# Optimization experiments

Hardware: AMD Instinct MI355X
Metric: run time of the kernel (lower is better)

Reference implementation:

```python
"""Hybrid bidirectional encoder trunk: 4 interleaved residual layers.

Layer i uses token mixer (i mod 3) alone, each followed by a dense SwiGLU FFN:
  mixer 0 (A): FNet Fourier mixing, Re(2-D DFT over (positions, 128-channel group)) per
               channel group, then a linear map
  mixer 1 (B): bidirectional S5 diagonal complex state-space layer (16-channel groups,
               64 complex states per group, ZOH, associative scan per direction),
               Re(C h) + D*x, GELU, GLU
  mixer 2 (C): LongNet-style dilated sliding-window attention with three head groups
               (window, dilation) = (128,1), (512,4), (2048,16), centred windows,
               QK-norm, shared T5 relative-position bias, groups merged by softmax
               denominators
Pattern for DEPTH=4: A, B, C, A.

Inputs : x (BATCH, SEQ, D_MODEL) float32 plus all parameters (see setup_inputs).
Output : (BATCH, SEQ, D_MODEL).
"""
import math
import jax, jax.numpy as jnp
from jax import lax
import numpy as np

D_MODEL = 1024
BATCH = 8
SEQ = 2048
DEPTH = 4

N_MIXERS = 3
EPS = 1e-6
D_FF = -(-8 * D_MODEL // (3 * 256)) * 256
FOURIER_GROUP = 128
N_FOURIER_GROUPS = D_MODEL // FOURIER_GROUP
S5_GROUP = 16
S5_GROUPS = D_MODEL // S5_GROUP
S5_STATE = 64
S5_DT_MIN = 1e-3
S5_DT_MAX = 1e-1
HEAD_DIM = 64
HEADS_PER_GROUP = D_MODEL // HEAD_DIM
DILATED_GROUPS = ((128, 1), (512, 4), (2048, 16))
N_ATTN_GROUPS = len(DILATED_GROUPS)
N_ATTN_HEADS = N_ATTN_GROUPS * HEADS_PER_GROUP
QKV_WIDTH = N_ATTN_GROUPS * 3 * HEADS_PER_GROUP * HEAD_DIM
ATTN_OUT = HEADS_PER_GROUP * HEAD_DIM
NUM_BUCKETS = 32
MAX_DISTANCE = 1024
N_LAYERS_A = (DEPTH + 2) // 3
N_LAYERS_B = (DEPTH + 1) // 3
N_LAYERS_C = DEPTH // 3


def rms_norm(x, g):
    xf = x.astype(jnp.float32)
    y = xf * lax.rsqrt(jnp.mean(xf * xf, axis=-1, keepdims=True) + EPS)
    return (y * g.astype(jnp.float32)).astype(x.dtype)


def swiglu(h, w_gate_up, w_down):
    gate, up = jnp.split(h @ w_gate_up, 2, axis=-1)
    return (jax.nn.silu(gate) * up) @ w_down


def fourier_mixer(h, w_out):
    b, s, d = h.shape
    hg = h.astype(jnp.float32).reshape(b, s, N_FOURIER_GROUPS, FOURIER_GROUP)
    f = jnp.fft.fft2(hg, axes=(1, 3), norm="ortho").real
    return f.reshape(b, s, d).astype(h.dtype) @ w_out


def _s5_direction(u, lam_re, lam_im, log_dt, b_re, b_im, c_re, c_im, reverse):
    f32 = jnp.float32
    lam = lax.complex(lam_re.astype(f32), lam_im.astype(f32))
    dt = jnp.exp(log_dt.astype(f32))[:, None]
    lam_bar = jnp.exp(lam * dt)
    b_bar = ((lam_bar - 1.0) / lam)[..., None] * lax.complex(b_re.astype(f32), b_im.astype(f32))
    bu = lax.complex(jnp.einsum('bsgp,gnp->bsgn', u, b_bar.real),
                     jnp.einsum('bsgp,gnp->bsgn', u, b_bar.imag))
    a = jnp.broadcast_to(lam_bar, bu.shape)

    def combine(e1, e2):
        a1, x1 = e1
        a2, x2 = e2
        return a1 * a2, a2 * x1 + x2

    _, hs = lax.associative_scan(combine, (a, bu), axis=1, reverse=reverse)
    c = lax.complex(c_re.astype(f32), c_im.astype(f32))
    return jnp.einsum('gpn,bsgn->bsgp', c, hs).real


def s5_mixer(h, lam_re, lam_im, log_dt, b_re, b_im, c_re, c_im, d_skip, w_glu):
    b, s, d = h.shape
    hf = h.astype(jnp.float32)
    u = hf.reshape(b, s, S5_GROUPS, S5_GROUP)
    y_fwd = _s5_direction(u, lam_re[0], lam_im[0], log_dt[0], b_re[0], b_im[0], c_re[0], c_im[0], False)
    y_bwd = _s5_direction(u, lam_re[1], lam_im[1], log_dt[1], b_re[1], b_im[1], c_re[1], c_im[1], True)
    y = (y_fwd + y_bwd).reshape(b, s, d) + d_skip.astype(jnp.float32) * hf
    g = jax.nn.gelu(y).astype(h.dtype)
    val, gate = jnp.split(g @ w_glu, 2, axis=-1)
    return val * jax.nn.sigmoid(gate)


def t5_bucket(rel):
    half = NUM_BUCKETS // 2
    max_exact = half // 2
    n = np.abs(rel)
    sign = (rel > 0).astype(np.int32) * half
    large = max_exact + (np.log(np.maximum(n, 1) / max_exact) / math.log(MAX_DISTANCE / max_exact)
                         * (half - max_exact)).astype(np.int32)
    large = np.minimum(large, half - 1)
    return (sign + np.where(n < max_exact, n, large)).astype(np.int32)


def head_rms_norm(t, g):
    tf = t.astype(jnp.float32)
    y = tf * lax.rsqrt(jnp.mean(tf * tf, axis=-1, keepdims=True) + EPS)
    return (y * g.astype(jnp.float32)).astype(t.dtype)


def dilated_group_attention(q, k, v, bias_g, dil, n_side):
    """Each query attends to keys at offsets j*dil, |j| <= n_side (itself included).
    Keys are gathered by stride: positions are split into `dil` residue classes, and
    inside each class the pattern is a banded window handled with blocks of n_side.
    q,k,v: (B,S,H,E); bias_g: (NUM_BUCKETS,H). Returns out (B,S,H,E), lse (B,S,H)."""
    bsz, s, nh, e = q.shape
    seg = s // dil
    blk = n_side
    nb = -(-seg // blk)
    segp = nb * blk

    def res(t):
        return t.reshape(bsz, seg, dil, nh, e).transpose(0, 2, 1, 3, 4)

    qb = jnp.pad(res(q), ((0, 0), (0, 0), (0, segp - seg), (0, 0), (0, 0))).reshape(bsz, dil, nb, blk, nh, e)

    def kv_blocks(t):
        tp = jnp.pad(res(t), ((0, 0), (0, 0), (blk, segp - seg + blk), (0, 0), (0, 0)))
        tp = tp.reshape(bsz, dil, nb + 2, blk, nh, e)
        return jnp.concatenate([tp[:, :, :-2], tp[:, :, 1:-1], tp[:, :, 2:]], axis=3)

    kb = kv_blocks(k)
    vb = kv_blocks(v)
    qi = np.arange(blk)[:, None]
    ki = np.arange(3 * blk)[None, :]
    off = ki - blk - qi
    band = np.abs(off) <= n_side
    key_idx = np.arange(nb)[:, None] * blk + np.arange(3 * blk)[None, :] - blk
    in_range = (key_idx >= 0) & (key_idx < seg)
    allowed = band[None] & in_range[:, None, :]
    buckets = t5_bucket(off * dil)
    bias = jnp.transpose(bias_g.astype(jnp.float32)[buckets], (2, 0, 1))

    sc = jnp.einsum('brnqhe,brnkhe->brnhqk', qb, kb, preferred_element_type=jnp.float32) * (e ** -0.5)
    sc = jnp.where(allowed[None, None, :, None], sc + bias, -1e30)
    m = jnp.max(sc, axis=-1, keepdims=True)
    p = jnp.exp(sc - m)
    den = jnp.sum(p, axis=-1, keepdims=True)
    o = jnp.einsum('brnhqk,brnkhe->brnqhe', (p / den).astype(v.dtype), vb)
    lse = (m + jnp.log(den))[..., 0]
    o = o.reshape(bsz, dil, segp, nh, e)[:, :, :seg].transpose(0, 2, 1, 3, 4).reshape(bsz, s, nh, e)
    lse = lse.transpose(0, 1, 2, 4, 3).reshape(bsz, dil, segp, nh)[:, :, :seg]
    lse = lse.transpose(0, 2, 1, 3).reshape(bsz, s, nh)
    return o, lse


def dilated_attention_mixer(h, w_qkv, q_gain, k_gain, w_o, rel_bias):
    b, s, d = h.shape
    qkv = (h @ w_qkv).reshape(b, s, N_ATTN_GROUPS, 3, HEADS_PER_GROUP, HEAD_DIM)
    outs = []
    lses = []
    for g, (window, dil) in enumerate(DILATED_GROUPS):
        q = head_rms_norm(qkv[:, :, g, 0], q_gain[g])
        k = head_rms_norm(qkv[:, :, g, 1], k_gain[g])
        v = qkv[:, :, g, 2]
        bias_g = rel_bias[:, g * HEADS_PER_GROUP:(g + 1) * HEADS_PER_GROUP]
        o, l = dilated_group_attention(q, k, v, bias_g, dil, (window // 2) // dil)
        outs.append(o)
        lses.append(l)
    wts = jax.nn.softmax(jnp.stack(lses, axis=0), axis=0)
    o = jnp.einsum('gbsh,gbshe->bshe', wts, jnp.stack(outs, axis=0).astype(jnp.float32))
    return o.reshape(b, s, ATTN_OUT).astype(h.dtype) @ w_o


def setup_inputs(seed: int = 0) -> dict:
    key = jax.random.key(seed)
    ks = jax.random.split(key, 24)
    f32 = jnp.float32
    d = D_MODEL

    def nrm(k, shape, scale):
        return jax.random.normal(k, shape, f32) * scale

    s5_shape = (N_LAYERS_B, 2, S5_GROUPS, S5_STATE)
    n_idx = jnp.arange(S5_STATE, dtype=f32)
    return {
        "x": nrm(ks[0], (BATCH, SEQ, d), 1.0),
        "norm_mix_g": 1.0 + nrm(ks[1], (DEPTH, d), 0.1),
        "norm_ffn_g": 1.0 + nrm(ks[2], (DEPTH, d), 0.1),
        "fnet_w_out": nrm(ks[3], (N_LAYERS_A, d, d), d ** -0.5),
        "s5_lambda_re": -0.5 + nrm(ks[4], s5_shape, 0.01),
        "s5_lambda_im": math.pi * n_idx + nrm(ks[5], s5_shape, 0.01),
        "s5_log_dt": jax.random.uniform(ks[6], (N_LAYERS_B, 2, S5_GROUPS), f32,
                                        math.log(S5_DT_MIN), math.log(S5_DT_MAX)),
        "s5_b_re": nrm(ks[7], (N_LAYERS_B, 2, S5_GROUPS, S5_STATE, S5_GROUP), (2 * S5_GROUP) ** -0.5),
        "s5_b_im": nrm(ks[8], (N_LAYERS_B, 2, S5_GROUPS, S5_STATE, S5_GROUP), (2 * S5_GROUP) ** -0.5),
        "s5_c_re": nrm(ks[9], (N_LAYERS_B, 2, S5_GROUPS, S5_GROUP, S5_STATE), S5_STATE ** -0.5),
        "s5_c_im": nrm(ks[10], (N_LAYERS_B, 2, S5_GROUPS, S5_GROUP, S5_STATE), S5_STATE ** -0.5),
        "s5_d": nrm(ks[11], (N_LAYERS_B, d), 1.0),
        "s5_w_glu": nrm(ks[12], (N_LAYERS_B, d, 2 * d), d ** -0.5),
        "attn_w_qkv": nrm(ks[13], (N_LAYERS_C, d, QKV_WIDTH), d ** -0.5),
        "attn_q_gain": 1.0 + nrm(ks[14], (N_LAYERS_C, N_ATTN_GROUPS, HEAD_DIM), 0.1),
        "attn_k_gain": 1.0 + nrm(ks[15], (N_LAYERS_C, N_ATTN_GROUPS, HEAD_DIM), 0.1),
        "attn_w_o": nrm(ks[16], (N_LAYERS_C, ATTN_OUT, d), ATTN_OUT ** -0.5),
        "rel_bias": nrm(ks[17], (NUM_BUCKETS, N_ATTN_HEADS), 0.5),
        "ffn_w_gate_up": nrm(ks[18], (DEPTH, d, 2 * D_FF), d ** -0.5),
        "ffn_w_down": nrm(ks[19], (DEPTH, D_FF, d), D_FF ** -0.5),
    }


def reference(x, norm_mix_g, norm_ffn_g, fnet_w_out, s5_lambda_re, s5_lambda_im, s5_log_dt,
              s5_b_re, s5_b_im, s5_c_re, s5_c_im, s5_d, s5_w_glu, attn_w_qkv, attn_q_gain,
              attn_k_gain, attn_w_o, rel_bias, ffn_w_gate_up, ffn_w_down):
    counts = [0, 0, 0]
    for i in range(DEPTH):
        kind = i % N_MIXERS
        j = counts[kind]
        counts[kind] += 1
        h = rms_norm(x, norm_mix_g[i])
        if kind == 0:
            mix = fourier_mixer(h, fnet_w_out[j])
        elif kind == 1:
            mix = s5_mixer(h, s5_lambda_re[j], s5_lambda_im[j], s5_log_dt[j], s5_b_re[j], s5_b_im[j],
                           s5_c_re[j], s5_c_im[j], s5_d[j], s5_w_glu[j])
        else:
            mix = dilated_attention_mixer(h, attn_w_qkv[j], attn_q_gain[j], attn_k_gain[j],
                                          attn_w_o[j], rel_bias)
        x = x + mix.astype(x.dtype)
        h = rms_norm(x, norm_ffn_g[i])
        x = x + swiglu(h, ffn_w_gate_up[i], ffn_w_down[i]).astype(x.dtype)
    return x
```

## Files before the change

kernel.hip:

```cpp
#include <hip/hip_runtime.h>
#include <cstdio>
#include <cstdint>

#define LAS __attribute__((address_space(3)))
#define GAS __attribute__((address_space(1)))
typedef unsigned short bf16_t;
typedef short bf16x8 __attribute__((ext_vector_type(8)));
typedef float f32x4 __attribute__((ext_vector_type(4)));
typedef float f32x2 __attribute__((ext_vector_type(2)));
typedef float f32x16 __attribute__((ext_vector_type(16)));
typedef unsigned u32x4 __attribute__((ext_vector_type(4)));
typedef unsigned u32x2 __attribute__((ext_vector_type(2)));
typedef GAS unsigned gu32;

constexpr int BATCH = 8, SEQ = 2048, DM = 1024, MTOK = BATCH * SEQ, DFF = 2816, DEPTH = 4;
constexpr float EPS = 1e-6f;
constexpr float LOG2E = 1.4426950408889634f;

__device__ __forceinline__ unsigned f2bf(float f) { unsigned u = __builtin_bit_cast(unsigned, f); return (u + 0x7fffu + ((u >> 16) & 1u)) >> 16; }
typedef __bf16 bf16x2_t __attribute__((ext_vector_type(2)));
__device__ __forceinline__ unsigned pk2(float lo, float hi) { const f32x2 v = {lo, hi}; return __builtin_bit_cast(unsigned, __builtin_convertvector(v, bf16x2_t)); }
__device__ __forceinline__ float bf2f(unsigned short h) { return __builtin_bit_cast(float, (unsigned)h << 16); }
__device__ __forceinline__ float bflo(unsigned w) { return __builtin_bit_cast(float, w << 16); }
__device__ __forceinline__ float bfhi(unsigned w) { return __builtin_bit_cast(float, w & 0xffff0000u); }
__device__ __forceinline__ float fast_rcp(float x) { return __builtin_amdgcn_rcpf(x); }
__device__ __forceinline__ float fast_exp2(float x) { return __builtin_amdgcn_exp2f(x); }
__device__ __forceinline__ float sigmoidf_(float x) { return fast_rcp(1.0f + fast_exp2(-LOG2E * x)); }
__device__ __forceinline__ float rstd_of(float ss) { return __builtin_amdgcn_rsqf(ss * (1.0f / DM) + EPS); }
template <int NS4> __device__ __forceinline__ float rstd_tok_u(const float* ssp, int tok) {
    const f32x4* p = (const f32x4*)(ssp + (size_t)tok * 32); f32x4 v[NS4];
#pragma unroll
    for (int i = 0; i < NS4; ++i) v[i] = p[i];
    float s = 0.f;
#pragma unroll
    for (int i = 0; i < NS4; ++i) s += (v[i][0] + v[i][1]) + (v[i][2] + v[i][3]);
    return rstd_of(s);
}
template <int NS4> __device__ __forceinline__ float rstd_tok_u64(const float* ssp, int tok) {
    const f32x4* p = (const f32x4*)(ssp + (size_t)tok * 64); f32x4 v[NS4];
#pragma unroll
    for (int i = 0; i < NS4; ++i) v[i] = p[i];
    float s = 0.f;
#pragma unroll
    for (int i = 0; i < NS4; ++i) s += (v[i][0] + v[i][1]) + (v[i][2] + v[i][3]);
    return rstd_of(s);
}
__device__ __forceinline__ float rstd_tok(const float* ssp, int tok, int ns4) { return ns4 == 16 ? rstd_tok_u64<16>(ssp, tok) : (ns4 == 8 ? rstd_tok_u<8>(ssp, tok) : rstd_tok_u<4>(ssp, tok)); }

namespace pg8 {
constexpr int BM = 256, BK = 64, HALF = 128, HTB = HALF * BK * 2  , STAGE_BYTES = 8 * HTB, NXCD = 8, WGM = 8;
__host__ __device__ __forceinline__ int lds_byte(int r, int c) { const int st = (r >> 4) * 2 + (c >> 5), rr = r & 15, cc = c & 31, ob = rr * 64 + cc * 2; return st * 1024 + (ob ^ (((ob >> 9) & 1) << 5)); }
__host__ __device__ __forceinline__ void stage_rc(int b, int& R, int& C) { const int st = b / 1024, sb = b % 1024, swz = sb ^ (((sb >> 9) & 1) << 5); R = (st >> 1) * 16 + swz / 64; C = (st & 1) * 32 + (swz % 64) / 2; }

struct Unit { int pm, pn; };
struct Geo {
    const char* A; const char* B; int K, nM, nN;
    unsigned rsA, rsB, hsA, hsB;
    size_t tsA, tsB;
    int modeA, modeB;
    int bsel;
    unsigned kwA;
    int dil;
    __device__ __forceinline__ size_t gather(int p) const {
        const int b = p >> 3, vin0 = (p & 7) * 256;
        const int tok0 = dil == 1 ? vin0 : (dil == 4 ? ((vin0 & 511) * 4 + (vin0 >> 9)) : (vin0 >> 7));
        return (size_t)(b * 2048 + tok0) * 2048u;
    }
    __device__ __forceinline__ size_t offA(const Unit& u) const { return (size_t)kwA * (unsigned)u.pn + (modeA == 2 ? (size_t)((u.pm >> 3) * 2048 + (u.pm & 7) * 8) * 2048u : (modeA ? gather(u.pm) : (size_t)u.pm * tsA)); }
    __device__ __forceinline__ size_t offB(const Unit& u) const { const int i = bsel ? (u.pm >> 2) : u.pn; return modeB ? gather(i) : (size_t)i * tsB; }
};
struct StaticOrder {
    int nM, nN, nwg, G, c;
    __device__ void init(int nM_, int nN_, int G_, int c_) { nM = nM_; nN = nN_; nwg = nM * nN; G = G_; c = c_; }
    __device__ bool next(int i, Unit& u) const {
        const long L = (long)i * G + c; if (L >= nwg) return false;
        int wgid = (int)L; { const int q = nwg / NXCD, r = nwg % NXCD, xcd = wgid % NXCD, off = wgid / NXCD; wgid = (xcd < r ? xcd * (q + 1) : r * (q + 1) + (xcd - r) * q) + off; }
        const int nig = WGM * nN, gid = wgid / nig, fm = gid * WGM, gsz = (nM - fm) < WGM ? (nM - fm) : WGM;
        u.pm = fm + ((wgid % nig) % gsz); u.pn = (wgid % nig) / gsz; return true;
    }
};

template <class Epi>
__device__ __forceinline__ void gemm_phase(LAS unsigned char* lds, const Geo g, const StaticOrder& S, const Epi& E) {
    int tid_ = threadIdx.x; asm volatile("" : "+v"(tid_));
    const int tid = tid_, wid = __builtin_amdgcn_readfirstlane(tid >> 6), lane = tid & 63, wr = wid >> 2, wc = wid & 3, fr = lane & 15, fq = lane >> 4;
    const int K = g.K, nt = K / BK;
    unsigned voffA[2], voffB[2];
#pragma unroll
    for (int i = 0; i < 2; ++i) { int R, C; stage_rc(tid * 16 + i * 8192, R, C); voffA[i] = (g.modeA == 2 ? (unsigned)((R & 31) * 64 + (R >> 5)) * 2048u : (unsigned)R * g.rsA) + (unsigned)C * 2u; voffB[i] = (unsigned)R * g.rsB + (unsigned)C * 2u; }
    const size_t kstep = (size_t)(BK * 2);
    const size_t hstepA = g.hsA, hstepB = g.hsB;
    const unsigned ldsw = (unsigned)wid * 1024u;
    const int aoff = lds_byte(wr * 64 + fr, fq * 8), boff = lds_byte(wc * 32 + fr, fq * 8);
#define PG8_SA(b, h) (((b) * 2 + (h)) * HTB)
#define PG8_SB(b, h) ((4 + (b) * 2 + (h)) * HTB)
#define PG8_STAGE(bufoff, gbase, voff) do { _Pragma("unroll") for (int _i = 0; _i < 2; ++_i) \
        __builtin_amdgcn_global_load_lds((const unsigned*)((const char*)(gbase) + (voff)[_i]), (LAS unsigned*)(lds + (bufoff) + ldsw + _i * 8192), 16, 0, 0); } while (0)
#define PG8_LDA(dst, b, h) do { _Pragma("unroll") for (int m = 0; m < 4; ++m) _Pragma("unroll") for (int k = 0; k < 2; ++k) dst[m][k] = *(const LAS bf16x8*)(lds + PG8_SA(b, h) + aoff + m * 2048 + k * 1024); } while (0)
#define PG8_LDB(dst, b, h) do { _Pragma("unroll") for (int n = 0; n < 2; ++n) _Pragma("unroll") for (int k = 0; k < 2; ++k) dst[n][k] = *(const LAS bf16x8*)(lds + PG8_SB(b, h) + boff + n * 2048 + k * 1024); } while (0)
#define PG8_MMA(ai, bj, At, Bt) do { __builtin_amdgcn_s_setprio(1); _Pragma("unroll") for (int m = 0; m < 4; ++m) _Pragma("unroll") for (int n = 0; n < 2; ++n) _Pragma("unroll") for (int k = 0; k < 2; ++k) \
        acc[ai][bj][m][n] = __builtin_amdgcn_mfma_f32_16x16x32_bf16(Bt[n][k], At[m][k], acc[ai][bj][m][n], 0, 0, 0); __builtin_amdgcn_s_setprio(0); } while (0)
#define PG8_WAIT_V(n) asm volatile("s_waitcnt vmcnt(" #n ")" ::: "memory")
#define PG8_WAIT_L(n) asm volatile("s_waitcnt lgkmcnt(" #n ")" ::: "memory")
#define PG8_BAR __builtin_amdgcn_s_barrier()
#define PG8_SCHED __builtin_amdgcn_sched_barrier(0)
    Unit cur, nxt; int ui = 0;
    if (!S.next(0, cur)) return;
    f32x4 acc[2][2][4][2];
#pragma unroll
    for (int a = 0; a < 2; ++a)
#pragma unroll
        for (int b = 0; b < 2; ++b)
#pragma unroll
            for (int m = 0; m < 4; ++m)
#pragma unroll
                for (int n = 0; n < 2; ++n) acc[a][b][m][n] = (f32x4){0.f, 0.f, 0.f, 0.f};
    bf16x8 At[4][2], B0[2][2], B1[2][2];
    const char* cA = g.A + g.offA(cur); const char* cB = g.B + g.offB(cur);
    PG8_STAGE(PG8_SB(0, 0), cB, voffB); PG8_STAGE(PG8_SB(0, 1), cB + hstepB, voffB); PG8_STAGE(PG8_SA(0, 0), cA, voffA); PG8_STAGE(PG8_SA(0, 1), cA + hstepA, voffA);
    E.pre(S);
    if (wr == 1) PG8_BAR;
    PG8_WAIT_V(2); PG8_BAR;
    PG8_STAGE(PG8_SB(1, 0), cB + kstep, voffB); PG8_STAGE(PG8_SA(1, 0), cA + kstep, voffA); PG8_STAGE(PG8_SB(1, 1), cB + hstepB + kstep, voffB);
    PG8_WAIT_V(6); PG8_BAR;
    for (;;) {
        const bool has_next = S.next(ui + 1, nxt);
        const char* nA = has_next ? g.A + g.offA(nxt) : cA; const char* nB = has_next ? g.B + g.offB(nxt) : cB;
        for (int t = 0; t < nt; t += 2) {
            const bool last = (t == nt - 2);
            const char* a1 = cA + (size_t)(t + 1) * kstep;
            const char* a2 = last ? nA : cA + (size_t)(t + 2) * kstep; const char* b2 = last ? nB : cB + (size_t)(t + 2) * kstep;
            const char* a3 = a2 + kstep; const char* b3 = b2 + kstep;
            PG8_LDB(B0, 0, 0); PG8_LDB(B1, 0, 1); PG8_SCHED; PG8_LDA(At, 0, 0); PG8_STAGE(PG8_SA(1, 1), a1 + hstepA, voffA);
            PG8_WAIT_V(8); PG8_WAIT_L(0); PG8_BAR; PG8_MMA(0, 0, At, B0); PG8_MMA(0, 1, At, B1); PG8_BAR; PG8_SCHED;
            PG8_LDA(At, 0, 1); PG8_STAGE(PG8_SB(0, 0), b2, voffB); PG8_STAGE(PG8_SB(0, 1), b2 + hstepB, voffB); PG8_STAGE(PG8_SA(0, 0), a2, voffA);
            PG8_WAIT_V(8); PG8_WAIT_L(0); PG8_BAR; PG8_MMA(1, 0, At, B0); PG8_MMA(1, 1, At, B1); PG8_BAR; PG8_SCHED;
            PG8_LDB(B0, 1, 0); PG8_LDB(B1, 1, 1); PG8_SCHED; PG8_LDA(At, 1, 0); PG8_STAGE(PG8_SA(0, 1), a2 + hstepA, voffA);
            PG8_WAIT_V(8); PG8_WAIT_L(0); PG8_BAR; PG8_MMA(0, 0, At, B0); PG8_MMA(0, 1, At, B1); PG8_BAR; PG8_SCHED;
            PG8_LDA(At, 1, 1); PG8_STAGE(PG8_SB(1, 0), b3, voffB); PG8_STAGE(PG8_SB(1, 1), b3 + hstepB, voffB); PG8_STAGE(PG8_SA(1, 0), a3, voffA);
            PG8_WAIT_V(8); PG8_WAIT_L(0); PG8_BAR; PG8_MMA(1, 0, At, B0); PG8_MMA(1, 1, At, B1); PG8_BAR; PG8_SCHED;
        }
        if (wr == 0) PG8_BAR;
        E(acc, cur, ui, wr, wc, fr, fq);
        if (!has_next) break;
#pragma unroll
        for (int a = 0; a < 2; ++a)
#pragma unroll
            for (int b = 0; b < 2; ++b)
#pragma unroll
                for (int m = 0; m < 4; ++m)
#pragma unroll
                    for (int n = 0; n < 2; ++n) acc[a][b][m][n] = (f32x4){0.f, 0.f, 0.f, 0.f};
        cur = nxt; cA = nA; cB = nB; ++ui;
        if (wr == 1) PG8_BAR;
    }
    PG8_WAIT_V(0);
    PG8_BAR;
#undef PG8_SA
#undef PG8_SB
#undef PG8_STAGE
#undef PG8_LDA
#undef PG8_LDB
#undef PG8_MMA
#undef PG8_WAIT_V
#undef PG8_WAIT_L
#undef PG8_BAR
#undef PG8_SCHED
}
}
namespace epi {
using pg8::Unit;
typedef const f32x4 (&AccRef)[2][2][4][2];

__device__ __forceinline__ int tokmap(int vin, int dil) {
    return dil == 1 ? vin : (dil == 4 ? ((vin & 511) * 4 + (vin >> 9)) : ((vin & 127) * 16 + (vin >> 7)));
}

struct ColScale {
    bf16_t* out; const float* ss; int ns4, mode, dil; LAS float* rl;
    __device__ __forceinline__ void operator()(AccRef acc, const Unit& u, int ui, int wr, int wc, int fr_, int fq_) const {
        int fr = fr_, fq = fq_; asm volatile("" : "+v"(fr), "+v"(fq));
        const int b = u.pn >> 3, cin0 = (u.pn & 7) * 256;
        f32x4 sc[2][2];
#pragma unroll
        for (int bj = 0; bj < 2; ++bj)
#pragma unroll
            for (int n = 0; n < 2; ++n) sc[bj][n] = *(const LAS f32x4*)(rl + ui * 256 + bj * 128 + wc * 32 + n * 16 + 4 * fq);
#pragma unroll
        for (int ai = 0; ai < 2; ++ai)
#pragma unroll
            for (int m = 0; m < 4; ++m) {
                const int row = u.pm * 256 + ai * 128 + wr * 64 + m * 16 + fr;
                bf16_t* rp;
                if (mode == 0) rp = out + ((size_t)(b * 1024 + (row & 1023)) * 4096 + (row >> 10) * 2048);
                else rp = out + (size_t)(b * 1024 + row) * 2048;
#pragma unroll
                for (int bj = 0; bj < 2; ++bj)
#pragma unroll
                    for (int n = 0; n < 2; ++n) {
                        const int cb = cin0 + wc * 32 + bj * 128 + n * 16;
                        const int c = mode == 0 ? cb + 4 * fq : cb + 8 * (fq & 1) + 4 * (fq >> 1);
                        const f32x4 v = acc[ai][bj][m][n] * sc[bj][n];
                        u32x2 w; w.x = pk2(v[0], v[1]); w.y = pk2(v[2], v[3]);
                        *(u32x2*)(rp + c) = w;
                    }
            }
    }
};

struct FnetStore {
    bf16_t* gt; const float* ss; int ns4; LAS float* rl;
    __device__ __forceinline__ void operator()(AccRef acc, const Unit& u, int ui, int wr, int wc, int fr_, int fq_) const {
        int fr = fr_, fq = fq_; asm volatile("" : "+v"(fr), "+v"(fq));
        const int b = u.pm >> 3, tb = (u.pm & 7) * 8;
#pragma unroll
        for (int ai = 0; ai < 2; ++ai)
#pragma unroll
            for (int m = 0; m < 4; ++m) {
                const int rl_ = ai * 128 + wr * 64 + m * 16 + fr, s2 = tb + (rl_ >> 5), cell = (rl_ & 31) ^ ((s2 & 1) << 2); const float r = rl[ui * 256 + rl_];
#pragma unroll
                for (int bj = 0; bj < 2; ++bj)
#pragma unroll
                    for (int n = 0; n < 2; ++n) {
                        const int nblk = 8 * u.pn + 4 * bj + wc;
                        const f32x4 v = acc[ai][bj][m][n] * r; u32x2 w; w.x = pk2(v[0], v[1]); w.y = pk2(v[2], v[3]);
                        *(u32x2*)(gt + ((((size_t)(b * 64 + nblk) * 2 + n) * 64 + s2) * 32 + cell) * 16 + 4 * fq) = w;
                    }
            }
    }
};

struct Resid {
    float* xout; bf16_t* xb; float* ssn; int glu;
    __device__ __forceinline__ void operator()(AccRef acc, const Unit& u, int ui, int wr, int wc, int fr_, int fq_) const {
        int fr = fr_, fq = fq_; asm volatile("" : "+v"(fr), "+v"(fq));
        const int row0 = u.pm * 256 + wr * 64 + fr;
#pragma unroll
        for (int ai = 0; ai < 2; ++ai) {
            u32x4 bs[4][2];
#pragma unroll
            for (int m = 0; m < 4; ++m) { const size_t ro = (size_t)(row0 + ai * 128 + m * 16) * DM;
                if (glu) { bs[m][0] = *(const u32x4*)(xb + ro + 128 * u.pn + 32 * wc + 8 * fq); bs[m][1] = (u32x4){0u, 0u, 0u, 0u}; }
                else {
#pragma unroll
                    for (int bj = 0; bj < 2; ++bj) bs[m][bj] = *(const u32x4*)(xb + ro + u.pn * 256 + bj * 128 + wc * 32 + 8 * fq); } }
            asm volatile("" ::: "memory");
#pragma unroll
            for (int m = 0; m < 4; ++m) {
                const int tok = row0 + ai * 128 + m * 16; const size_t ro = (size_t)tok * DM; float s2 = 0.f;
                if (glu) {
                    const int j = 128 * u.pn + 32 * wc + 8 * fq; const u32x4 b4 = bs[m][0]; float o[8];
                    const float bv[8] = {bflo(b4.x), bfhi(b4.x), bflo(b4.y), bfhi(b4.y), bflo(b4.z), bfhi(b4.z), bflo(b4.w), bfhi(b4.w)};
#pragma unroll
                    for (int bj = 0; bj < 2; ++bj)
#pragma unroll
                        for (int e = 0; e < 4; ++e) { const float v = bv[4 * bj + e] + acc[ai][bj][m][0][e] * sigmoidf_(acc[ai][bj][m][1][e]); o[4 * bj + e] = v; s2 += v * v; }
                    if (xout) { *(f32x4*)(xout + ro + j) = (f32x4){o[0], o[1], o[2], o[3]}; *(f32x4*)(xout + ro + j + 4) = (f32x4){o[4], o[5], o[6], o[7]}; }
                    else { u32x4 w; w.x = pk2(o[0], o[1]); w.y = pk2(o[2], o[3]); w.z = pk2(o[4], o[5]); w.w = pk2(o[6], o[7]); *(u32x4*)(xb + ro + j) = w; }
                } else {
#pragma unroll
                    for (int bj = 0; bj < 2; ++bj) {
                        const int c = u.pn * 256 + bj * 128 + wc * 32 + 8 * fq; const u32x4 b4 = bs[m][bj];
                        const f32x4 o0 = (f32x4){bflo(b4.x), bfhi(b4.x), bflo(b4.y), bfhi(b4.y)} + acc[ai][bj][m][0], o1 = (f32x4){bflo(b4.z), bfhi(b4.z), bflo(b4.w), bfhi(b4.w)} + acc[ai][bj][m][1];
                        s2 += ((o0[0] * o0[0] + o0[1] * o0[1]) + (o0[2] * o0[2] + o0[3] * o0[3])) + ((o1[0] * o1[0] + o1[1] * o1[1]) + (o1[2] * o1[2] + o1[3] * o1[3]));
                        if (xout) { __builtin_nontemporal_store(o0, (f32x4*)(xout + ro + c)); __builtin_nontemporal_store(o1, (f32x4*)(xout + ro + c + 4)); }
                        else { u32x4 w; w.x = pk2(o0[0], o0[1]); w.y = pk2(o0[2], o0[3]); w.z = pk2(o1[0], o1[1]); w.w = pk2(o1[2], o1[3]); *(u32x4*)(xb + ro + c) = w; }
                    }
                }
                s2 += __shfl_xor(s2, 16); s2 += __shfl_xor(s2, 32);
                if (fq == 0 && ssn) ssn[(size_t)tok * 32 + u.pn * 4 + wc] = s2;
            }
        }
    }
};

struct SwiGlu {
    bf16_t* hd; const float* ss; int ns4; LAS float* rl;
    __device__ __forceinline__ void operator()(AccRef acc, const Unit& u, int ui, int wr, int wc, int fr_, int fq_) const {
        int fr = fr_, fq = fq_; asm volatile("" : "+v"(fr), "+v"(fq));
#pragma unroll
        for (int ai = 0; ai < 2; ++ai)
#pragma unroll
            for (int m = 0; m < 4; ++m) {
                const int rl_ = ai * 128 + wr * 64 + m * 16 + fr, tok = u.pm * 256 + rl_; const float r = rl[ui * 256 + rl_]; float h[8];
#pragma unroll
                for (int bj = 0; bj < 2; ++bj) {
                    const f32x4 ga = acc[ai][bj][m][0], ua = acc[ai][bj][m][1];
#pragma unroll
                    for (int e = 0; e < 4; ++e) { const float gg = r * ga[e]; h[4 * bj + e] = gg * sigmoidf_(gg) * (r * ua[e]); }
                }
                u32x4 w; w.x = pk2(h[0], h[1]); w.y = pk2(h[2], h[3]); w.z = pk2(h[4], h[5]); w.w = pk2(h[6], h[7]);
                *(u32x4*)(hd + (size_t)tok * DFF + 128 * u.pn + 32 * wc + 8 * fq) = w;
            }
    }
};

struct QkNorm {
    bf16_t* qc; bf16_t* kc; bf16_t* vc; const float* ss; int ns4; const float* qgain; const float* kgain; int dil; float qscale; LAS float* rl;
    __device__ __forceinline__ void operator()(AccRef acc, const Unit& u, int ui, int wr, int wc, int fr_, int fq_) const {
        int fr = fr_, fq = fq_; asm volatile("" : "+v"(fr), "+v"(fq));
        const int which = u.pn >> 2, hh = 4 * (u.pn & 3) + wc;
        if (which == 2) {
#pragma unroll
            for (int ai = 0; ai < 2; ++ai)
#pragma unroll
                for (int m = 0; m < 4; ++m) { const int rl_ = ai * 128 + wr * 64 + m * 16 + fr; const float r = rl[ui * 256 + rl_];
#pragma unroll
                    for (int bj = 0; bj < 2; ++bj) { const f32x4 a0 = acc[ai][bj][m][0] * r, a1 = acc[ai][bj][m][1] * r;
                        u32x4 w; w.x = pk2(a0[0], a0[1]); w.y = pk2(a0[2], a0[3]); w.z = pk2(a1[0], a1[1]); w.w = pk2(a1[2], a1[3]);
                        *(u32x4*)(vc + (size_t)(u.pm * 256 + rl_) * DM + hh * 64 + 32 * bj + 8 * fq) = w; } }
            return;
        }
        const float* gp = which ? kgain : qgain; const float osc = which ? 1.0f : qscale;
        bf16_t* ob = (which ? kc : qc) + hh * 64;
        f32x4 gn[2][2];
#pragma unroll
        for (int bj = 0; bj < 2; ++bj)
#pragma unroll
            for (int n = 0; n < 2; ++n) gn[bj][n] = *(const f32x4*)(gp + 32 * bj + 16 * n + 4 * fq) * osc;
        const int b = u.pm >> 3;
#pragma unroll
        for (int ai = 0; ai < 2; ++ai)
#pragma unroll
            for (int m = 0; m < 4; ++m) {
                const int rl_ = ai * 128 + wr * 64 + m * 16 + fr; const int v = u.pm * 256 + rl_;
                const float r = rl[ui * 256 + rl_]; float s2 = 0.f;
#pragma unroll
                for (int bj = 0; bj < 2; ++bj)
#pragma unroll
                    for (int n = 0; n < 2; ++n) { const f32x4 a = acc[ai][bj][m][n]; s2 += (a[0] * a[0] + a[1] * a[1]) + (a[2] * a[2] + a[3] * a[3]); }
                s2 += __shfl_xor(s2, 16); s2 += __shfl_xor(s2, 32);
                const float f = r * __builtin_amdgcn_rsqf(r * r * s2 * (1.0f / 64.0f) + EPS);
#pragma unroll
                for (int bj = 0; bj < 2; ++bj) { const f32x4 a0 = acc[ai][bj][m][0] * f * gn[bj][0], a1 = acc[ai][bj][m][1] * f * gn[bj][1];
                    u32x4 w; w.x = pk2(a0[0], a0[1]); w.y = pk2(a0[2], a0[3]); w.z = pk2(a1[0], a1[1]); w.w = pk2(a1[2], a1[3]); *(u32x4*)(ob + (size_t)v * DM + 16 * fq + 8 * bj) = w; }
            }
    }
};

struct StoreF32 {
    float* C;
    __device__ __forceinline__ void operator()(AccRef acc, const Unit& u, int ui, int wr, int wc, int fr_, int fq_) const {
        int fr = fr_, fq = fq_; asm volatile("" : "+v"(fr), "+v"(fq));
#pragma unroll
        for (int ai = 0; ai < 2; ++ai)
#pragma unroll
            for (int m = 0; m < 4; ++m) { float* rp = C + (size_t)(u.pm * 256 + ai * 128 + wr * 64 + m * 16 + fr) * 256 + wc * 32 + 4 * fq;
#pragma unroll
                for (int bj = 0; bj < 2; ++bj)
#pragma unroll
                    for (int n = 0; n < 2; ++n) *(f32x4*)(rp + bj * 128 + n * 16) = acc[ai][bj][m][n]; }
    }
};

struct S5Out {
    bf16_t* yb; const bf16_t* ucat; const float* dsk;
    __device__ __forceinline__ void operator()(AccRef acc, const Unit& u, int ui, int wr, int wc, int fr_, int fq_) const {
        int fr = fr_, fq = fq_; asm volatile("" : "+v"(fr), "+v"(fq));
        const int g = u.pm >> 2; const f32x4 dv = *(const f32x4*)(dsk + 16 * g + 4 * fq);
#pragma unroll
        for (int ai = 0; ai < 2; ++ai) {
            u32x2 hw[4][2][2];
#pragma unroll
            for (int m = 0; m < 4; ++m) { const int R = u.pm * 256 + ai * 128 + wr * 64 + m * 16 + fr;
#pragma unroll
                for (int bj = 0; bj < 2; ++bj)
#pragma unroll
                    for (int n = 0; n < 2; ++n) hw[m][bj][n] = *(const u32x2*)(ucat + (size_t)R * 512 + (8 * bj + 2 * wc + n) * 16 + 4 * fq); }
            asm volatile("" ::: "memory");
#pragma unroll
            for (int m = 0; m < 4; ++m) {
                const int R = u.pm * 256 + ai * 128 + wr * 64 + m * 16 + fr, bc = R & 1023, b = bc >> 7, c = bc & 127;
#pragma unroll
                for (int bj = 0; bj < 2; ++bj)
#pragma unroll
                    for (int n = 0; n < 2; ++n) {
                        const int i = 8 * bj + 2 * wc + n; const u32x2 h2 = hw[m][bj][n];
                        const float hn[4] = {bflo(h2.x), bfhi(h2.x), bflo(h2.y), bfhi(h2.y)}; const f32x4 a = acc[ai][bj][m][n]; float o[4];
#pragma unroll
                        for (int e = 0; e < 4; ++e) { const float y = a[e] + dv[e] * hn[e]; const float z = 1.5957691216057308f * (y + 0.044715f * y * y * y); o[e] = y * sigmoidf_(z); }
                        u32x2 w; w.x = pk2(o[0], o[1]); w.y = pk2(o[2], o[3]);
                        *(u32x2*)(yb + (size_t)(b * 2048 + 16 * c + i) * DM + 16 * g + 4 * fq) = w;
                    }
            }
        }
    }
};
}
constexpr size_t MiB = 1u << 20;
constexpr size_t WS_CTL = 0, CTL_ZERO_BYTES = 64 * 1024;
constexpr size_t WS_SMALL = 1 * MiB;
constexpr size_t WS_AL = WS_SMALL, WS_BTAB = WS_SMALL + 128 * 1024;
constexpr size_t WS_WA = WS_SMALL + 256 * 1024, WS_WB = WS_SMALL + 320 * 1024, WS_TW = WS_SMALL + 384 * 1024;
constexpr size_t WS_WUP = 2 * MiB;
constexpr size_t WS_WDN = 46 * MiB;
constexpr size_t WS_WQK = 68 * MiB;
constexpr size_t WS_WOUT = 86 * MiB;
constexpr size_t WS_FH = 90 * MiB;
constexpr size_t WS_WGLU = 94 * MiB;
constexpr size_t WS_WO = 98 * MiB;
constexpr size_t WS_DFT = 100 * MiB;
constexpr size_t WS_ACAT = 116 * MiB;
constexpr size_t WS_BCAT = 132 * MiB;
constexpr size_t WS_XB = 140 * MiB;
constexpr size_t WS_R = 172 * MiB;
constexpr size_t WS_GT = WS_R;
constexpr size_t WS_RF = WS_R + 96 * MiB;
constexpr size_t WS_HD = WS_R;
constexpr size_t WS_UCAT = WS_R, WS_SBUF = WS_R + 64 * MiB, WS_YBUF = WS_R + 128 * MiB;
constexpr size_t WS_QC = WS_R, WS_KC = WS_R + 32 * MiB, WS_VC = WS_R + 64 * MiB, WS_OACC = WS_R + 96 * MiB, WS_LACC = WS_R + 128 * MiB;
constexpr size_t WS_SSP = 332 * MiB;
constexpr size_t WS_END = 348 * MiB;
constexpr int CW_BAR = 4096;
constexpr int CW_ADONE = 9216;
constexpr int CW_GMAP = 8192;

constexpr int RING_BYTES = 131072;
constexpr int LDS_WB_OFF = RING_BYTES, LDS_WB_ROW = 272, LDS_WB_BYTES = 64 * LDS_WB_ROW;
constexpr int LDSCTL_OFF = LDS_WB_OFF + LDS_WB_BYTES, MISC_OFF = LDSCTL_OFF + 320;
constexpr int LDS_BYTES = 163840;
constexpr int NWAVES = 8, NTHREADS = 512;

#define XB_TMO      128
#define XB_XCNT(j)  (256  + 64 * (j))
#define XB_XSUB(j)  (1280 + 64 * (j))
#define XB_XGEN(j)  (2304 + 64 * (j))
#define XB_TOP      3328
#define XB_TOPGEN   3392
#define XCD_BAR_WORDS 3456
#define XB_SPIN_CAP (1u << 20)
__device__ __forceinline__ unsigned xb_ld(unsigned* p)              { return __hip_atomic_load(p, __ATOMIC_RELAXED, __HIP_MEMORY_SCOPE_AGENT); }
__device__ __forceinline__ unsigned xb_add(unsigned* p, unsigned v) { return __hip_atomic_fetch_add(p, v, __ATOMIC_RELAXED, __HIP_MEMORY_SCOPE_AGENT); }
__device__ __forceinline__ unsigned xb_xcc_id() { return (unsigned)__builtin_amdgcn_s_getreg((3 << 11) | 20) & 0xFu; }
#define XB_SPIN(cond, bar) do { unsigned _sp = 0; while (cond) { __builtin_amdgcn_s_sleep(1); \
    if ((++_sp & 255u) == 0u) { if (xb_ld(&(bar)[XB_TMO])) break; if (_sp > XB_SPIN_CAP) { atomicAdd(&(bar)[XB_TMO], 1u); break; } } } } while (0)
struct XcdBarrier { unsigned* bar; unsigned x; volatile LAS unsigned* st; };
__device__ __forceinline__ XcdBarrier xcd_barrier_post(unsigned* bar, volatile LAS unsigned* st) {
    XcdBarrier b; b.bar = bar; b.x = xb_xcc_id(); b.st = st;
    if (threadIdx.x == 0) (void)xb_add(&bar[XB_XCNT(b.x)], 1u);
    return b;
}
__device__ __forceinline__ void xcd_barrier_complete(unsigned* bar, unsigned x, unsigned& nloc, unsigned& nx) {
    const unsigned G = gridDim.x * gridDim.y * gridDim.z;
    unsigned sum, cnt, mine, sp = 0u;
    for (;;) {
        sum = 0u; cnt = 0u; mine = 0u;
#pragma unroll
        for (unsigned j = 0; j < 16; ++j) { const unsigned c = xb_ld(&bar[XB_XCNT(j)]); sum += c; cnt += (c > 0u) ? 1u : 0u; mine = (j == x) ? c : mine; }
        if (sum == G) break;
        __builtin_amdgcn_s_sleep(1);
        if ((++sp & 255u) == 0u) { if (xb_ld(&bar[XB_TMO])) break; if (sp > XB_SPIN_CAP) { atomicAdd(&bar[XB_TMO], 1u); break; } }
    }
    nloc = mine > 0u ? mine : 1u; nx = cnt > 0u ? cnt : 1u;
}
__device__ __forceinline__ void xcd_barrier(const XcdBarrier& b, const bool local = false, const char* pf = nullptr, const unsigned pfrs = 0u) {
    asm volatile("s_waitcnt vmcnt(0)" ::: "memory");
    __syncthreads();
    unsigned t0 = 0u, t1 = 0u, t2 = 0u;
    if (pf != nullptr && threadIdx.x >= 64) {
        const int l = (int)threadIdx.x - 64;
        const char* p0 = pf + (size_t)(l >> 2) * pfrs + (l & 3) * 128;
        const char* p1 = pf + (size_t)((l + 448) >> 2) * pfrs + ((l + 448) & 3) * 128;
        asm volatile("global_load_dword %0, %1, off" : "=v"(t0) : "v"(p0) : "memory");
        asm volatile("global_load_dword %0, %1, off" : "=v"(t1) : "v"(p1) : "memory");
        if (l < 128) { const char* p2 = pf + (size_t)((l + 896) >> 2) * pfrs + ((l + 896) & 3) * 128; asm volatile("global_load_dword %0, %1, off" : "=v"(t2) : "v"(p2) : "memory"); }
    }
    if (threadIdx.x == 0) {
        unsigned* bar = b.bar;
        __builtin_amdgcn_s_waitcnt(0);
        unsigned nloc = b.st[0], nx = b.st[1];
        if (nloc == 0u) { xcd_barrier_complete(bar, b.x, nloc, nx); b.st[0] = nloc; b.st[1] = nx; }
        const unsigned old = xb_add(&bar[XB_XSUB(b.x)], 1u);
        const unsigned gen = old / nloc;
        if (old + 1u == (gen + 1u) * nloc) {
            __builtin_amdgcn_fence(__ATOMIC_RELEASE, "agent");
            asm volatile("s_waitcnt vmcnt(0)" ::: "memory");
            if (!local) {
                const unsigned og = xb_add(&bar[XB_TOP], 1u);
                const unsigned tg = og / nx;
                if (og + 1u == (tg + 1u) * nx) xb_add(&bar[XB_TOPGEN], 1u);
                else XB_SPIN(xb_ld(&bar[XB_TOPGEN]) == tg, bar);
            }
            __builtin_amdgcn_fence(__ATOMIC_ACQUIRE, "agent");
            xb_add(&bar[XB_XGEN(b.x)], 1u);
            asm volatile("s_waitcnt vmcnt(0)" ::: "memory");
        } else {
            XB_SPIN(xb_ld(&bar[XB_XGEN(b.x)]) == gen, bar);
            __builtin_amdgcn_fence(__ATOMIC_ACQUIRE, "agent");
            asm volatile("s_waitcnt vmcnt(0)" ::: "memory");
        }
    }
    __syncthreads();
    if (pf != nullptr) { asm volatile("s_waitcnt vmcnt(0)" ::: "memory"); asm volatile("" :: "v"(t0), "v"(t1), "v"(t2)); }
}

struct Args { const float* in[20]; float* out; unsigned char* ws; int ph_lo, ph_hi; };
typedef const __attribute__((address_space(4))) Args* KArgs;
struct Frame {
    LAS unsigned char* lds; int tid, lane, wave, vcu, G; KArgs ka;
    __device__ __forceinline__ const float* in(int i) const { return ka->in[i]; }
    __device__ __forceinline__ float* out() const { return ka->out; }
    __device__ __forceinline__ unsigned char* ws() const { return ka->ws; }
};
#define LDS_WAIT() asm volatile("s_waitcnt lgkmcnt(0)" ::: "memory")
__device__ __forceinline__ float wave_sum(float v) {
#pragma unroll
    for (int o = 1; o < 64; o <<= 1) v += __shfl_xor(v, o);
    return v;
}

__device__ __forceinline__ int colmap(int n, int cmode, int cpar) {
    if (cmode == 0) return n + cpar;
    if (cmode == 1) return ((n >> 4) & 1) * cpar + 128 * (n >> 8) + 32 * ((n >> 5) & 3) + 8 * ((n >> 2) & 3) + 4 * ((n >> 7) & 1) + (n & 3);
    if (cmode == 3) return (n & ~31) + 8 * ((n >> 2) & 3) + 4 * ((n >> 4) & 1) + (n & 3) + cpar;
    const int pn = n >> 8, bj = (n >> 7) & 1, wc = (n >> 5) & 3, i = n & 31;
    if (pn >= 8) return cpar * 3072 + 2048 + (4 * (pn & 3) + wc) * 64 + 32 * bj + 8 * ((n >> 2) & 3) + 4 * ((n >> 4) & 1) + (n & 3);
    return cpar * 3072 + (pn >> 2) * 1024 + (4 * (pn & 3) + wc) * 64 + 32 * bj + i;
}
__device__ __forceinline__ int fnet_freq(int p) { return p <= 63 ? p + 1 : (p == 64 ? 0 : p); }
struct TItem { const float* W; bf16_t* WT; const float* scale; int K, ldsrc, Nd, cmode, cpar, item, kperm; };
__device__ __forceinline__ void ti_load(const TItem& T, int lane, f32x4 (&v)[8]) {
    const int nblk = T.Nd / 32, kb = T.item / nblk, nb = T.item % nblk, k0 = 64 * kb, n0 = 32 * nb;
    const int c4 = lane & 7, kr = lane >> 3, scol = colmap(n0 + 4 * c4, T.cmode, T.cpar);
#pragma unroll
    for (int i = 0; i < 8; ++i) { const int kd = k0 + 8 * i + kr, ks_ = T.kperm ? (kd & ~127) + fnet_freq(kd & 127) : kd; v[i] = __builtin_nontemporal_load((const f32x4*)(T.W + (size_t)ks_ * T.ldsrc + scol)); }
}
__device__ __forceinline__ void ti_finish(const TItem& T, int lane, const f32x4 (&v)[8], LAS float* scr) {
    const int nblk = T.Nd / 32, kb = T.item / nblk, nb = T.item % nblk, k0 = 64 * kb, n0 = 32 * nb;
    const int c4 = lane & 7, kr = lane >> 3, c = lane & 7;
    f32x4 s0 = {1.f, 1.f, 1.f, 1.f}, s1 = s0;
    if (T.scale) { s0 = *(const f32x4*)(T.scale + k0 + 8 * c); s1 = *(const f32x4*)(T.scale + k0 + 8 * c + 4); }
#pragma unroll
    for (int i = 0; i < 8; ++i) { LAS float* d = scr + (8 * i + kr) * 33 + 4 * c4; d[0] = v[i][0]; d[1] = v[i][1]; d[2] = v[i][2]; d[3] = v[i][3]; }
    LDS_WAIT(); asm volatile("" ::: "memory");
#pragma unroll
    for (int j = 0; j < 4; ++j) { const int n = (lane >> 3) + 8 * j; const LAS float* s = scr + (8 * c) * 33 + n;
        u32x4 o; o.x = pk2(s[0 * 33] * s0[0], s[1 * 33] * s0[1]); o.y = pk2(s[2 * 33] * s0[2], s[3 * 33] * s0[3]); o.z = pk2(s[4 * 33] * s1[0], s[5 * 33] * s1[1]); o.w = pk2(s[6 * 33] * s1[2], s[7 * 33] * s1[3]);
        *(GAS u32x4*)(T.WT + (size_t)(n0 + n) * T.K + k0 + 8 * c) = o; }
    LDS_WAIT(); asm volatile("" ::: "memory");
}

__device__ __forceinline__ int t5_bucket(int rel) {
    const int n = rel < 0 ? -rel : rel; int bk;
    if (n < 8) bk = n; else if (n < 15) bk = 8; else if (n < 27) bk = 9; else if (n < 50) bk = 10; else if (n < 91) bk = 11; else if (n < 166) bk = 12; else if (n < 305) bk = 13; else if (n < 559) bk = 14; else bk = 15;
    return bk + (rel > 0 ? 16 : 0);
}

__device__ __forceinline__ void s5_prep_group(Frame& F, int g) {
    LAS float* apow = (LAS float*)F.lds;
    LAS float* bbar = apow + 2 * 17 * 64 * 2;
    LAS float* ccl = bbar + 2 * 64 * 16 * 2;
    LAS float* ktab = ccl + 2 * 16 * 64 * 2;
    const float* lre = F.in(4); const float* lim = F.in(5); const float* ldt = F.in(6); const float* bre = F.in(7); const float* bim = F.in(8); const float* cre = F.in(9); const float* cim = F.in(10);
    const int t = F.tid;
    if (t < 128) {
        const int d = t >> 6, n = t & 63, ix = (d * 64 + g) * 64 + n;
        const float lr = lre[ix], li = lim[ix], dt = expf(ldt[d * 64 + g]);
        float sn, cs; sincospif(li * dt * 0.3183098861837907f, &sn, &cs);
        const float em1 = expm1f(lr * dt), mag = em1 + 1.0f, ar = mag * cs, ai = mag * sn;
        float pr = 1.0f, pi = 0.0f;
        for (int tau = 0; tau <= 16; ++tau) { apow[((d * 17 + tau) * 64 + n) * 2] = pr; apow[((d * 17 + tau) * 64 + n) * 2 + 1] = pi; const float nr = pr * ar - pi * ai, ni = pr * ai + pi * ar; pr = nr; pi = ni; }
        ((float*)(F.ws() + WS_AL))[ix * 2] = apow[((d * 17 + 16) * 64 + n) * 2]; ((float*)(F.ws() + WS_AL))[ix * 2 + 1] = apow[((d * 17 + 16) * 64 + n) * 2 + 1];
        float sh, ch; sincospif(li * dt * 0.15915494309189535f, &sh, &ch);
        const float nr = em1 * cs - 2.0f * sh * sh, ni = ai;
        const float den = lr * lr + li * li;
        const float cr = (nr * lr + ni * li) / den, ci = (ni * lr - nr * li) / den;
        for (int q = 0; q < 16; ++q) { const float br = bre[(size_t)ix * 16 + q], bi = bim[(size_t)ix * 16 + q];
            bbar[((d * 64 + n) * 16 + q) * 2] = cr * br - ci * bi; bbar[((d * 64 + n) * 16 + q) * 2 + 1] = cr * bi + ci * br; }
    }
    for (int i = t; i < 2048; i += NTHREADS) { const int d = i >> 10, p = (i >> 6) & 15, n = i & 63; const size_t ix = ((size_t)(d * 64 + g) * 16 + p) * 64 + n; ccl[i * 2] = cre[ix]; ccl[i * 2 + 1] = cim[ix]; }
    __syncthreads();
    {
        const int d = t >> 8, p = (t >> 4) & 15, q = t & 15; float kacc[16];
#pragma unroll
        for (int tau = 0; tau < 16; ++tau) kacc[tau] = 0.f;
        for (int n = 0; n < 64; ++n) {
            const f32x2 c2 = *(const LAS f32x2*)(ccl + ((d * 16 + p) * 64 + n) * 2), b2 = *(const LAS f32x2*)(bbar + ((d * 64 + n) * 16 + q) * 2);
            const float er = c2[0] * b2[0] - c2[1] * b2[1], ei = c2[0] * b2[1] + c2[1] * b2[0];
#pragma unroll
            for (int tau = 0; tau < 16; ++tau) { const f32x2 a2 = *(const LAS f32x2*)(apow + ((d * 17 + tau) * 64 + n) * 2); kacc[tau] += er * a2[0] - ei * a2[1]; }
        }
#pragma unroll
        for (int tau = 0; tau < 16; ++tau) ktab[((d * 16 + tau) * 16 + p) * 16 + q] = kacc[tau];
    }
    __syncthreads();
    bf16_t* acat = (bf16_t*)(F.ws() + WS_ACAT) + (size_t)g * 256 * 512;
    for (int pc = t; pc < 256 * 64; pc += NTHREADS) {
        const int R = pc >> 6, c0 = (pc & 63) * 8, i = R >> 4, p = R & 15; float v[8];
        if (c0 < 256) { const int j = c0 >> 4, q0 = c0 & 15;
#pragma unroll
            for (int e = 0; e < 8; ++e) { float s = 0.f; if (j <= i) s += ktab[((0 * 16 + (i - j)) * 16 + p) * 16 + q0 + e]; if (j >= i) s += ktab[((1 * 16 + (j - i)) * 16 + p) * 16 + q0 + e]; v[e] = s; }
        } else { const int ci_ = c0 - 256, d = ci_ >> 7, part = (ci_ >> 6) & 1, n0 = ci_ & 63, tau = d == 0 ? i + 1 : 16 - i;
#pragma unroll
            for (int e = 0; e < 8; ++e) { const int n = n0 + e; const float cr = ccl[((d * 16 + p) * 64 + n) * 2], ci = ccl[((d * 16 + p) * 64 + n) * 2 + 1], ar = apow[((d * 17 + tau) * 64 + n) * 2], ai = apow[((d * 17 + tau) * 64 + n) * 2 + 1];
                v[e] = part == 0 ? (cr * ar - ci * ai) : -(cr * ai + ci * ar); }
        }
        u32x4 o; o.x = pk2(v[0], v[1]); o.y = pk2(v[2], v[3]); o.z = pk2(v[4], v[5]); o.w = pk2(v[6], v[7]);
        *(GAS u32x4*)(acat + (size_t)R * 512 + c0) = o;
    }
    bf16_t* bcat = (bf16_t*)(F.ws() + WS_BCAT) + (size_t)g * 256 * 256;
    for (int pc = t; pc < 256 * 32; pc += NTHREADS) {
        const int Rb = pc >> 5, c0 = (pc & 31) * 8, d = Rb >> 7, part = (Rb >> 6) & 1, n = Rb & 63, j = c0 >> 4, q0 = c0 & 15, tau = d == 0 ? 15 - j : j;
        const float ar = apow[((d * 17 + tau) * 64 + n) * 2], ai = apow[((d * 17 + tau) * 64 + n) * 2 + 1]; float v[8];
#pragma unroll
        for (int e = 0; e < 8; ++e) { const float br = bbar[((d * 64 + n) * 16 + q0 + e) * 2], bi = bbar[((d * 64 + n) * 16 + q0 + e) * 2 + 1]; v[e] = part == 0 ? (ar * br - ai * bi) : (ar * bi + ai * br); }
        u32x4 o; o.x = pk2(v[0], v[1]); o.y = pk2(v[2], v[3]); o.z = pk2(v[4], v[5]); o.w = pk2(v[6], v[7]);
        *(GAS u32x4*)(bcat + (size_t)Rb * 256 + c0) = o;
    }
    __syncthreads();
}

__device__ __forceinline__ void fh_item(Frame& F, int item) {
    const int ls = item >> 5, pn = (item >> 3) & 3, rg = item & 7, bj = rg >> 2, q = rg & 3, layer = ls == 0 ? 0 : 3, t = F.tid;
    bf16_t* dst = (bf16_t*)(F.ws() + WS_FH) + ((size_t)(ls * 4 + pn) * 256 + 32 * rg) * 256;
    const float* gn = F.in(1) + layer * DM + 256 * pn;
    for (int i = t; i < 32 * 256; i += NTHREADS) { const int r = i >> 8, kk = i & 255, part = r >> 4, ch = r & 15, m = kk & 127;
        float v = 0.f;
        if ((kk >> 7) == bj) {
            const bool special = (q == 3 && ch == 15); const int k = special ? (part ? 64 : 0) : 16 * q + 1 + ch;
            float sn, cs; sincospif((float)((k * m) & 127) * (1.0f / 64.0f), &sn, &cs);
            v = ((part && !special) ? sn : cs) * gn[kk] * 0.08838834764831845f; }
        dst[i] = (bf16_t)f2bf(v); }
}

__device__ __forceinline__ void dft_tables_item(Frame& F) {
    bf16_t* wa = (bf16_t*)(F.ws() + WS_WA); bf16_t* wb = (bf16_t*)(F.ws() + WS_WB); float* tw = (float*)(F.ws() + WS_TW);
    const int t = F.tid;
    for (int i = t; i < 64 * 64; i += NTHREADS) { const int r = i >> 6, k = i & 63, po = r >> 5, s1 = r & 31, pi = k >> 5, s1p = k & 31;
        float sn, cs; sincospif((float)((s1 * s1p) & 31) * (1.0f / 16.0f), &sn, &cs);
        const float v = po == 0 ? (pi == 0 ? cs : -sn) : (pi == 0 ? -sn : -cs); wa[i] = (bf16_t)f2bf(v); }
    for (int i = t; i < 64 * 128; i += NTHREADS) { const int s2 = i >> 7, k = i & 127, part = k >> 6, s2p = k & 63;
        float sn, cs; sincospif((float)((s2 * s2p) & 63) * (1.0f / 32.0f), &sn, &cs);
        wb[i] = (bf16_t)f2bf((part == 0 ? cs : sn) * 0.022097086912079608f); }
    for (int i = t; i < 32 * 64; i += NTHREADS) { const int s1 = i >> 6, s2p = i & 63; float sn, cs; sincospif((float)(s1 * s2p) * (1.0f / 1024.0f), &sn, &cs); tw[2 * i] = cs; tw[2 * i + 1] = sn; }
}

__device__ __forceinline__ TItem prep_item(Frame& F, int set, int it) {
    constexpr int I_UP = 16 * 176, I_DN = 44 * 32, I_QKV = 16 * 96, I_WO = 16 * 32, I_GLU = 16 * 64;
    const int l = set; int r = it; TItem T; T.kperm = 0;
    if (r < I_UP) { T.W = F.in(18) + (size_t)l * DM * 2 * DFF; T.K = DM; T.ldsrc = 2 * DFF; T.WT = (bf16_t*)(F.ws() + WS_WUP) + (size_t)l * 2 * DFF * DM; T.Nd = 2 * DFF; T.cmode = 1; T.cpar = DFF; T.scale = F.in(2) + l * DM; T.item = r; return T; } r -= I_UP;
    if (r < I_DN) { T.W = F.in(19) + (size_t)l * DFF * DM; T.K = DFF; T.ldsrc = DM; T.WT = (bf16_t*)(F.ws() + WS_WDN) + (size_t)l * DM * DFF; T.Nd = DM; T.cmode = 3; T.cpar = 0; T.scale = nullptr; T.item = r; return T; } r -= I_DN;
    if (set == 0 || set == 3) { const int js = set == 0 ? 0 : 1; T.W = F.in(3) + (size_t)js * DM * DM; T.K = DM; T.ldsrc = DM; T.WT = (bf16_t*)(F.ws() + WS_WOUT) + (size_t)js * DM * DM; T.Nd = DM; T.cmode = 3; T.cpar = 0; T.scale = nullptr; T.item = r; T.kperm = 1; return T; }
    if (set == 1) {
        if (r < I_GLU) { T.W = F.in(12); T.K = DM; T.ldsrc = 2 * DM; T.WT = (bf16_t*)(F.ws() + WS_WGLU); T.Nd = 2 * DM; T.cmode = 1; T.cpar = DM; T.scale = nullptr; T.item = r; return T; }
        T.W = F.in(16); T.K = DM; T.ldsrc = DM; T.WT = (bf16_t*)(F.ws() + WS_WO); T.Nd = DM; T.cmode = 3; T.cpar = 0; T.scale = nullptr; T.item = r - I_GLU; return T; }
    { const int g = r / I_QKV; T.W = F.in(13); T.K = DM; T.ldsrc = 9216; T.WT = (bf16_t*)(F.ws() + WS_WQK) + (size_t)g * 3072 * DM; T.Nd = 3072; T.cmode = 2; T.cpar = g; T.scale = F.in(1) + 2 * DM; T.item = r % I_QKV; return T; }
}
__device__ __forceinline__ void prep_transposes(Frame& F, int set, int gw, int NGW) {
    LAS float* scr = (LAS float*)(F.lds + F.wave * 16384);
    constexpr int I_UP = 16 * 176, I_DN = 44 * 32, I_QKV = 16 * 96, I_WO = 16 * 32, I_GLU = 16 * 64;
    const int nitems = I_UP + I_DN + (set == 1 ? I_GLU + I_WO : 0) + (set == 2 ? 3 * I_QKV : 0) + ((set == 0 || set == 3) ? I_WO : 0);
    if (gw >= nitems) return;
    TItem T = prep_item(F, set, gw); f32x4 v[8], vn[8];
    ti_load(T, F.lane, v);
    for (int it = gw; it < nitems; it += NGW) {
        const bool more = it + NGW < nitems; TItem Tn = T;
        if (more) { Tn = prep_item(F, set, it + NGW); ti_load(Tn, F.lane, vn); }
        ti_finish(T, F.lane, v, scr);
        if (more) { T = Tn;
#pragma unroll
            for (int i = 0; i < 8; ++i) v[i] = vn[i]; }
    }
}
__device__ __forceinline__ void prep_background(Frame& F, int L) {
    const int bb = (int)blockIdx.x - 128; if (bb < 0 || L > 2) return;
    if (L == 0) { if (bb < 64) s5_prep_group(F, bb); else prep_transposes(F, 1, (bb - 64) * NWAVES + F.wave, 64 * NWAVES); }
    else prep_transposes(F, L + 1, bb * NWAVES + F.wave, 128 * NWAVES);
    if (L == 2 && bb < 32) fh_item(F, 32 + bb);
}

__device__ __forceinline__ void phase_prep(Frame& F) {
    for (int it = F.vcu; it < 32 + 1; it += F.G) {
        if (it < 32) fh_item(F, it); else dft_tables_item(F);
    }
    __syncthreads();
    { const float* rb = F.in(17); float* bt = (float*)(F.ws() + WS_BTAB);
      for (int i = F.vcu * NTHREADS + F.tid; i < 48 * 192; i += F.G * NTHREADS) { const int gh = i / 192, rel = i % 192 - 96, g = gh >> 4, dil = g == 0 ? 1 : (g == 1 ? 4 : 16);
          float gq = 0.f, gk = 0.f; for (int d = 0; d < 64; ++d) { gq = fmaxf(gq, fabsf(F.in(14)[g * 64 + d])); gk = fmaxf(gk, fabsf(F.in(15)[g * 64 + d])); }
          const float cb = 8.0f * LOG2E * gq * gk;
          bt[i] = rel == -96 ? cb : ((rel >= -64 && rel <= 64) ? rb[t5_bucket(rel * dil) * 48 + gh] * LOG2E - cb : -1e30f); } }
    const int gw = F.vcu * NWAVES + F.wave, NGW = F.G * NWAVES;
    prep_transposes(F, 0, gw, NGW);
    { float* ss0 = (float*)(F.ws() + WS_SSP); bf16_t* xb = (bf16_t*)(F.ws() + WS_XB);
      for (int m0 = gw; m0 < MTOK; m0 += 4 * NGW) {
          f32x4 v[4][4];
#pragma unroll
          for (int r = 0; r < 4; ++r) { const GAS f32x4* xr = (const GAS f32x4*)(F.in(0) + (size_t)(m0 + r * NGW) * DM) + F.lane;
#pragma unroll
              for (int j = 0; j < 4; ++j) v[r][j] = __builtin_nontemporal_load(&xr[64 * j]); }
#pragma unroll
          for (int r = 0; r < 4; ++r) { const int m = m0 + r * NGW; float s = 0.f;
#pragma unroll
              for (int j = 0; j < 4; ++j) s += (v[r][j][0] * v[r][j][0] + v[r][j][1] * v[r][j][1]) + (v[r][j][2] * v[r][j][2] + v[r][j][3] * v[r][j][3]);
              s = wave_sum(s); if (F.lane < 16) ss0[(size_t)m * 32 + F.lane] = F.lane == 0 ? s : 0.f;
              GAS u32x2* o8 = (GAS u32x2*)(xb + (size_t)m * DM) + F.lane;
#pragma unroll
              for (int j = 0; j < 4; ++j) { u32x2 w; w.x = pk2(v[r][j][0], v[r][j][1]); w.y = pk2(v[r][j][2], v[r][j][3]); o8[64 * j] = w; } } } }
}

__device__ __forceinline__ void s5_gather(Frame& F, int pm) {
    const bf16_t* x = (const bf16_t*)(F.ws() + WS_XB); const float* ss = (const float*)(F.ws() + WS_SSP) + (size_t)2 * MTOK * 32; bf16_t* uc = (bf16_t*)(F.ws() + WS_UCAT);
    const int g = pm >> 2, t2 = 2 * (pm & 3);
    const float* gn = F.in(1) + 1 * DM + 16 * g;
    f32x4 gv[4];
#pragma unroll
    for (int j = 0; j < 4; ++j) gv[j] = *(const f32x4*)(gn + 4 * j);
    for (int i0 = 0; i0 < 8; i0 += 4) {
        u32x4 x0[4], x1[4]; float r[4];
#pragma unroll
        for (int i = 0; i < 4; ++i) { const int loc = F.tid + 512 * (i0 + i), tok = (t2 + (loc >> 11)) * 2048 + (loc & 2047);
            const u32x4* xp = (const u32x4*)(x + (size_t)tok * DM + 16 * g); x0[i] = xp[0]; x1[i] = xp[1]; r[i] = rstd_tok(ss, tok, 4); }
#pragma unroll
        for (int i = 0; i < 4; ++i) { const int loc = F.tid + 512 * (i0 + i), b = t2 + (loc >> 11), s = loc & 2047, c = s >> 4, jj = s & 15; f32x4 v[4];
            v[0] = (f32x4){bflo(x0[i].x), bfhi(x0[i].x), bflo(x0[i].y), bfhi(x0[i].y)} * gv[0] * r[i]; v[1] = (f32x4){bflo(x0[i].z), bfhi(x0[i].z), bflo(x0[i].w), bfhi(x0[i].w)} * gv[1] * r[i];
            v[2] = (f32x4){bflo(x1[i].x), bfhi(x1[i].x), bflo(x1[i].y), bfhi(x1[i].y)} * gv[2] * r[i]; v[3] = (f32x4){bflo(x1[i].z), bfhi(x1[i].z), bflo(x1[i].w), bfhi(x1[i].w)} * gv[3] * r[i];
            u32x4 o0, o1; o0.x = pk2(v[0][0], v[0][1]); o0.y = pk2(v[0][2], v[0][3]); o0.z = pk2(v[1][0], v[1][1]); o0.w = pk2(v[1][2], v[1][3]);
            o1.x = pk2(v[2][0], v[2][1]); o1.y = pk2(v[2][2], v[2][3]); o1.z = pk2(v[3][0], v[3][1]); o1.w = pk2(v[3][2], v[3][3]);
            bf16_t* dp = uc + ((size_t)(g * 1024 + b * 128 + c) * 512 + jj * 16);
            *(u32x4*)dp = o0; *(u32x4*)(dp + 8) = o1; }
    }
}
__device__ __forceinline__ void phase_s5scan(Frame& F, int pm) {
    if (F.wave >= 4) return;
    const int dir = F.wave & 1, b = 2 * (pm & 3) + (F.wave >> 1), g = pm >> 2, n = F.lane;
    const float* al = (const float*)(F.ws() + WS_AL) + ((size_t)(dir * 64 + g) * 64 + n) * 2; const float ar = al[0], ai = al[1];
    const float* sb = (const float*)(F.ws() + WS_SBUF) + (size_t)(g * 1024 + b * 128) * 256 + dir * 128 + n;
    bf16_t* uc = (bf16_t*)(F.ws() + WS_UCAT) + (size_t)(g * 1024 + b * 128) * 512 + 256 + dir * 128 + n;
    float hr = 0.f, hi = 0.f;
    for (int c8 = 0; c8 < 128; c8 += 8) {
        float sr[8], si[8];
#pragma unroll
        for (int k = 0; k < 8; ++k) { const int c = dir == 0 ? c8 + k : 127 - (c8 + k); sr[k] = sb[(size_t)c * 256]; si[k] = sb[(size_t)c * 256 + 64]; }
#pragma unroll
        for (int k = 0; k < 8; ++k) { const int c = dir == 0 ? c8 + k : 127 - (c8 + k);
            uc[(size_t)c * 512] = (bf16_t)f2bf(hr); uc[(size_t)c * 512 + 64] = (bf16_t)f2bf(hi);
            const float nr = ar * hr - ai * hi + sr[k], ni = ar * hi + ai * hr + si[k]; hr = nr; hi = ni; }
    }
}

typedef short v4i16_t __attribute__((ext_vector_type(4)));
__device__ __forceinline__ v4i16_t lds_tr(LAS unsigned char* p) { return __builtin_amdgcn_ds_read_tr16_b64_v4i16((LAS v4i16_t*)p); }
__device__ __forceinline__ void phase_fdft(Frame& F) {
    const int lane = F.lane, w = F.wave, c31 = lane & 31, h = lane >> 5, blk = (lane >> 4) & 1, q = (lane & 15) >> 2, p = lane & 3;
    const bf16_t* gt = (const bf16_t*)(F.ws() + WS_GT); bf16_t* rf = (bf16_t*)(F.ws() + WS_RF);
    const bf16_t* wa = (const bf16_t*)(F.ws() + WS_WA); const bf16_t* wb = (const bf16_t*)(F.ws() + WS_WB); const float* tw = (const float*)(F.ws() + WS_TW);
    LAS unsigned char* img = F.lds; LAS unsigned char* wbl = F.lds + LDS_WB_OFF;
    for (int i = F.tid; i < 64 * 16; i += NTHREADS) { const int r = i >> 4, ch = i & 15; *(LAS u32x4*)(wbl + r * LDS_WB_ROW + ch * 16) = *(const u32x4*)(wb + r * 128 + ch * 8); }
    {
        const int b = (int)blockIdx.x & 7, nblk = (int)blockIdx.x >> 3, it = b * 64 + nblk, jb = nblk >> 2, qs = nblk & 3;
        LAS bf16_t* stash = (LAS bf16_t*)(F.lds + LDSCTL_OFF + 4096);
        {
            const char* src = (const char*)(gt + (size_t)it * 65536) + lane * 16;
#pragma unroll
            for (int i = 0; i < 16; ++i) __builtin_amdgcn_global_load_lds((const unsigned*)(src + (w * 16 + i) * 1024), (LAS unsigned*)(img + (w * 16 + i) * 1024), 16, 0, 0);
            asm volatile("s_waitcnt vmcnt(0)" ::: "memory");
        }
        __syncthreads();
        {
            bf16x8 wf[2][4];
#pragma unroll
            for (int nt = 0; nt < 2; ++nt)
#pragma unroll
                for (int ks = 0; ks < 4; ++ks) wf[nt][ks] = *(const bf16x8*)(wa + (nt * 32 + c31) * 64 + 16 * ks + 8 * h);
            for (int cgi = 0; cgi < 4; ++cgi) {
                const int s2b = 2 * (w + 8 * cgi), s2r = s2b + blk;
                f32x16 acc[2] = {{}, {}};
#pragma unroll
                for (int ks = 0; ks < 4; ++ks) {
                    const int pi = ks >> 1, s1p0 = 16 * (ks & 1) + 8 * h + q;
                    LAS unsigned char* a0 = img + ((pi * 64 + s2r) * 32 + ((s1p0) ^ (blk << 2))) * 32 + 8 * p;
                    LAS unsigned char* a1 = img + ((pi * 64 + s2r) * 32 + ((s1p0 + 4) ^ (blk << 2))) * 32 + 8 * p;
                    const v4i16_t lo = lds_tr(a0), hi = lds_tr(a1);
                    const bf16x8 af = {lo[0], lo[1], lo[2], lo[3], hi[0], hi[1], hi[2], hi[3]};
#pragma unroll
                    for (int nt = 0; nt < 2; ++nt) acc[nt] = __builtin_amdgcn_mfma_f32_32x32x16_bf16(af, wf[nt][ks], acc[nt], 0, 0, 0);
                }
#pragma unroll
                for (int jj = 0; jj < 2; ++jj) {
                    const int s2 = s2b + jj; f32x2 cs; { float sn_, cs_; sincospif((float)(c31 * s2) * (1.0f / 1024.0f), &sn_, &cs_); cs[0] = cs_; cs[1] = sn_; }
#pragma unroll
                    for (int u2 = 0; u2 < 2; ++u2) {
                        const int tq = 2 * jj + u2, nq = 2 * u2 + h; float re[4], im[4];
#pragma unroll
                        for (int e = 0; e < 4; ++e) { const float tr = acc[0][4 * tq + e], ti = acc[1][4 * tq + e]; re[e] = tr * cs[0] + ti * cs[1]; im[e] = ti * cs[0] - tr * cs[1]; }
                        const int slot = (c31 ^ (((s2 & 3) * 4 + nq) * 2)) * 8;
                        u32x2 wr_, wi_; wr_.x = pk2(re[0], re[1]); wr_.y = pk2(re[2], re[3]); wi_.x = pk2(im[0], im[1]); wi_.y = pk2(im[2], im[3]);
                        *(LAS u32x2*)(img + ((0 * 64 + s2) * 4 + nq) * 256 + slot) = wr_;
                        *(LAS u32x2*)(img + ((1 * 64 + s2) * 4 + nq) * 256 + slot) = wi_;
                    }
                }
                asm volatile("s_waitcnt lgkmcnt(0)" ::: "memory");
            }
        }
        __syncthreads();
        {
            for (int sbi = 0; sbi < 2; ++sbi) {
                const int s1b = 2 * (w + 8 * sbi), s1r = s1b + blk;
                f32x16 acc[2] = {{}, {}}, aci[2] = {{}, {}};
#pragma unroll
                for (int ks = 0; ks < 8; ++ks) {
                    const int part = ks >> 2, s2p0 = 16 * (ks & 3) + 8 * h + q;
                    const int slot = (s1r ^ ((q * 4 + p) * 2)) * 8;
                    const v4i16_t lo = lds_tr(img + ((part * 64 + s2p0) * 4 + p) * 256 + slot), hi = lds_tr(img + ((part * 64 + s2p0 + 4) * 4 + p) * 256 + slot);
                    const bf16x8 af = {lo[0], lo[1], lo[2], lo[3], hi[0], hi[1], hi[2], hi[3]};
#pragma unroll
                    for (int nt = 0; nt < 2; ++nt) { const bf16x8 wfr = *(const LAS bf16x8*)(wbl + (nt * 32 + c31) * LDS_WB_ROW + 32 * ks + 16 * h);
                        acc[nt] = __builtin_amdgcn_mfma_f32_32x32x16_bf16(af, wfr, acc[nt], 0, 0, 0); }
                    if (qs == 3) {
#pragma unroll
                        for (int nt = 0; nt < 2; ++nt) { u32x4 wi = *(const LAS u32x4*)(wbl + (nt * 32 + c31) * LDS_WB_ROW + 32 * (ks ^ 4) + 16 * h);
                            if (part == 0) { wi.x ^= 0x80008000u; wi.y ^= 0x80008000u; wi.z ^= 0x80008000u; wi.w ^= 0x80008000u; }
                            aci[nt] = __builtin_amdgcn_mfma_f32_32x32x16_bf16(af, __builtin_bit_cast(bf16x8, wi), aci[nt], 0, 0, 0); }
                    }
                }
                asm volatile("" ::: "memory");
#pragma unroll
                for (int nt = 0; nt < 2; ++nt)
#pragma unroll
                    for (int x = 0; x < 2; ++x) {
                        const int s = s1b + x + 32 * (32 * nt + c31), tok = b * 2048 + s, tokm = b * 2048 + ((2048 - s) & 2047);
#pragma unroll
                        for (int u2 = 0; u2 < 2; ++u2) { const int tq = 2 * x + u2, nq = 2 * u2 + h;
                            u32x2 wv; wv.x = pk2(acc[nt][4 * tq + 0], acc[nt][4 * tq + 1]); wv.y = pk2(acc[nt][4 * tq + 2], acc[nt][4 * tq + 3]); *(u32x2*)(rf + (size_t)tok * DM + 128 * jb + 16 * qs + 4 * nq) = wv;
                            u32x2 wm; wm.x = pk2(acc[nt][4 * tq + 3], acc[nt][4 * tq + 2]); wm.y = pk2(acc[nt][4 * tq + 1], acc[nt][4 * tq + 0]); *(u32x2*)(rf + (size_t)tokm * DM + 128 * jb + 124 - 16 * qs - 4 * nq) = wm; }
                        if (qs == 3 && h == 1) { stash[s] = (bf16_t)f2bf(acc[nt][4 * (2 * x + 1) + 3]); stash[2048 + s] = (bf16_t)f2bf(aci[nt][4 * (2 * x + 1) + 3]); }
                    }
            }
        }
        if (qs == 3) {
            asm volatile("s_waitcnt vmcnt(0) lgkmcnt(0)" ::: "memory");
            __syncthreads();
            for (int s = F.tid; s < 2048; s += NTHREADS) { const int sm = (2048 - s) & 2047;
                const float ca = 0.5f * (bf2f(stash[s]) + bf2f(stash[sm])), cb = -0.5f * (bf2f(stash[2048 + s]) + bf2f(stash[2048 + sm]));
                bf16_t* o = rf + (size_t)(b * 2048 + s) * DM + 128 * jb; o[64] = (bf16_t)f2bf(ca); o[63] = (bf16_t)f2bf(cb); }
        }
        __syncthreads();
    }
}

constexpr int AT_KROW = 144, AT_VROW = 192, AT_KT = 0, AT_VT = 384 * AT_KROW, AT_TAB = AT_VT + 384 * AT_VROW;
__device__ __forceinline__ void phase_attn(Frame& F, int g) {
    const int dil = g == 0 ? 1 : (g == 1 ? 4 : 16), seg = 2048 / dil, lane = F.lane, q = lane & 31, h = lane >> 5, t = F.tid, w = F.wave;
    const bf16_t* Qc = (const bf16_t*)(F.ws() + WS_QC); const bf16_t* Kc = (const bf16_t*)(F.ws() + WS_KC); const bf16_t* Vc = (const bf16_t*)(F.ws() + WS_VC);
    bf16_t* oacc = (bf16_t*)(F.ws() + WS_OACC); float* lacc = (float*)(F.ws() + WS_LACC);
    LAS unsigned char* Kt = F.lds + AT_KT; LAS unsigned char* Vt = F.lds + AT_VT; LAS float* tab = (LAS float*)(F.lds + AT_TAB);
    const int vb = F.vcu, b = vb >> 5, hh = (vb >> 1) & 15, half = vb & 1;
    if (t < 192) tab[t] = ((const float*)(F.ws() + WS_BTAB))[(g * 16 + hh) * 192 + t];
    u32x4 kst[6], vst[6];
    const __amdgpu_buffer_rsrc_t krs = __builtin_amdgcn_make_buffer_rsrc((void*)(Kc + (size_t)b * 2048 * DM), 0, 2048 * 2048, 0x00020000);
    const __amdgpu_buffer_rsrc_t vrs = __builtin_amdgcn_make_buffer_rsrc((void*)(Vc + (size_t)b * 2048 * DM), 0, 2048 * 2048, 0x00020000);
    const int kvo = (t >> 3) * 2048 + hh * 128 + (t & 7) * 16;
    const int kls = (t >> 3) * AT_KROW + (t & 7) * 16, vls = (t >> 3) * AT_VROW + (t & 7) * 16;
#define AT_LOAD(cs_) do { _Pragma("unroll") for (int i = 0; i < 6; ++i) { \
        kst[i] = __builtin_bit_cast(u32x4, __builtin_amdgcn_raw_buffer_load_b128(krs, kvo, ((cs_) - 64 + 64 * i) * 2048, 0)); \
        vst[i] = __builtin_bit_cast(u32x4, __builtin_amdgcn_raw_buffer_load_b128(vrs, kvo, ((cs_) - 64 + 64 * i) * 2048, 0)); } } while (0)
#define AT_STORE() do { _Pragma("unroll") for (int i = 0; i < 6; ++i) { \
        *(LAS u32x4*)(Kt + kls + i * (64 * AT_KROW)) = kst[i]; *(LAS u32x4*)(Vt + vls + i * (64 * AT_VROW)) = vst[i]; } } while (0)
    AT_LOAD(half * 1024);
    bf16x8 qf[4], qn[4];
    { const bf16_t* qp = Qc + (size_t)(b * 2048 + half * 1024 + 32 * w + q) * DM + hh * 64 + 8 * h;
#pragma unroll
      for (int s = 0; s < 4; ++s) qf[s] = *(const bf16x8*)(qp + 16 * s); }
    AT_STORE();
    __syncthreads();
    for (int rd = 0; rd < 4; ++rd) {
        const int cs = half * 1024 + 256 * rd;
        if (rd < 3) AT_LOAD(cs + 256);
        const int vin0 = cs + 32 * w, r = vin0 / seg, m0 = vin0 & (seg - 1);
        const int tok = b * 2048 + (m0 + q) * dil + r;
        if (rd < 3) { const bf16_t* qp = Qc + (size_t)(b * 2048 + vin0 + 256 + q) * DM + hh * 64 + 8 * h;
#pragma unroll
            for (int s = 0; s < 4; ++s) qn[s] = *(const bf16x8*)(qp + 16 * s); }
        u32x2 old[2][4]; float lo = 0.f;
        if (g != 0) { lo = lacc[tok * 16 + hh];
#pragma unroll
            for (int db = 0; db < 2; ++db)
#pragma unroll
                for (int tq = 0; tq < 4; ++tq) old[db][tq] = *(const u32x2*)(oacc + (size_t)tok * DM + hh * 64 + 32 * db + 8 * tq + 4 * h); }
        f32x16 O[2] = {{}, {}}; float l = 0.f;
#pragma unroll
        for (int kb = 0; kb < 5; ++kb) {
            const int mk0 = m0 - 64 + 32 * kb; const bool valid = (mk0 >= 0) && (mk0 < seg);
            if (!valid) continue;
            const LAS unsigned char* kp = Kt + (32 * (w + kb) + q) * AT_KROW + 16 * h;
            f32x16 a = {};
#pragma unroll
            for (int s = 0; s < 4; ++s) { const bf16x8 kf = *(const LAS bf16x8*)(kp + 32 * s); a = __builtin_amdgcn_mfma_f32_32x32x16_bf16(kf, qf[s], a, 0, 0, 0); }
#pragma unroll
            for (int e = 0; e < 16; ++e) { const int key = (e & 3) + 8 * (e >> 2) + 4 * h; const float bias = tab[32 * kb - 64 + key - q + 96]; const float p = fast_exp2(a[e] + bias); a[e] = p; l += p; }
#pragma unroll
            for (int s2 = 0; s2 < 2; ++s2) {
                u32x4 pw; pw.x = pk2(a[8 * s2 + 0], a[8 * s2 + 1]); pw.y = pk2(a[8 * s2 + 2], a[8 * s2 + 3]); pw.z = pk2(a[8 * s2 + 4], a[8 * s2 + 5]); pw.w = pk2(a[8 * s2 + 6], a[8 * s2 + 7]);
                const bf16x8 pb = __builtin_bit_cast(bf16x8, pw);
#pragma unroll
                for (int db = 0; db < 2; ++db) {
                    LAS unsigned char* va = Vt + (32 * (w + kb) + 16 * s2 + 4 * h + ((lane & 15) >> 2)) * AT_VROW + (32 * db + 16 * ((lane >> 4) & 1) + 4 * (lane & 3)) * 2;
                    const v4i16_t lo = lds_tr(va), hi = lds_tr(va + 8 * AT_VROW);
                    const bf16x8 vf = {lo[0], lo[1], lo[2], lo[3], hi[0], hi[1], hi[2], hi[3]};
                    O[db] = __builtin_amdgcn_mfma_f32_32x32x16_bf16(vf, pb, O[db], 0, 0, 0);
                }
            }
            __builtin_amdgcn_sched_barrier(0);
        }
        l += __shfl_xor(l, 32);
        const float mx = tab[0];
        {
            const float inv = fast_rcp(l), lse = mx + __builtin_amdgcn_logf(l);
            float wo = 0.f, wn = 1.f, ln = lse;
            if (g != 0) { const float mm = fmaxf(lo, lse); ln = mm + __builtin_amdgcn_logf(fast_exp2(lo - mm) + fast_exp2(lse - mm)); wo = fast_exp2(lo - ln); wn = fast_exp2(lse - ln); }
            wn *= inv;
#pragma unroll
            for (int db = 0; db < 2; ++db)
#pragma unroll
                for (int tq = 0; tq < 4; ++tq) {
                    bf16_t* op = oacc + (size_t)tok * DM + hh * 64 + 32 * db + 8 * tq + 4 * h; float o[4];
#pragma unroll
                    for (int e = 0; e < 4; ++e) o[e] = O[db][4 * tq + e] * wn;
                    if (g != 0) { const u32x2 ow = old[db][tq]; o[0] += wo * bflo(ow.x); o[1] += wo * bfhi(ow.x); o[2] += wo * bflo(ow.y); o[3] += wo * bfhi(ow.y); }
                    u32x2 wv; wv.x = pk2(o[0], o[1]); wv.y = pk2(o[2], o[3]); *(u32x2*)op = wv;
                }
            if (h == 0) lacc[tok * 16 + hh] = ln;
        }
        __syncthreads();
        if (rd < 3) { AT_STORE(); __syncthreads();
#pragma unroll
            for (int s = 0; s < 4; ++s) qf[s] = qn[s]; }
    }
#undef AT_LOAD
#undef AT_STORE
}
#ifndef MK_ONE_LAUNCH
#define MK_ONE_LAUNCH 1
#endif
constexpr int NPHASES = 26;
enum PhaseKind { PK_PREP = 0, PK_G1, PK_G2, PK_UP, PK_DOWN, PK_S5PRE, PK_S5A, PK_S5SCAN, PK_S5C, PK_GLU, PK_QK, PK_ATT, PK_WO, PK_FC };
struct PhaseDesc { int kind, layer, g, nobar; };
__device__ __forceinline__ PhaseDesc phase_desc(int ph) {
    PhaseDesc d; d.g = 0; d.nobar = 0;
    if (ph == 0) { d.kind = PK_PREP; d.layer = 0; return d; }
    if (ph <= 5) { d.layer = 0; d.kind = ph == 1 ? PK_G1 : ph == 2 ? PK_G2 : ph == 3 ? PK_FC : ph == 4 ? PK_UP : PK_DOWN; return d; }
    if (ph <= 11) { d.layer = 1; d.kind = ph == 6 ? PK_S5A : ph == 7 ? PK_S5SCAN : ph == 8 ? PK_S5C : ph == 9 ? PK_GLU : ph == 10 ? PK_UP : PK_DOWN; d.nobar = (ph == 6 || ph == 7) ? 2 : 0; return d; }
    if (ph <= 20) { d.layer = 2; if (ph <= 17) { const int q = ph - 12; d.g = q >> 1; d.kind = (q & 1) ? PK_ATT : PK_QK; } else d.kind = ph == 18 ? PK_WO : ph == 19 ? PK_UP : PK_DOWN; return d; }
    d.layer = 3; d.kind = ph == 21 ? PK_G1 : ph == 22 ? PK_G2 : ph == 23 ? PK_FC : ph == 24 ? PK_UP : PK_DOWN; return d;
}

struct EpiAny {
    int pk, L, gg; LAS float* rl;
    __device__ __forceinline__ void pre(const pg8::StaticOrder& S) const {
        if (!(pk == PK_G1 || pk == PK_UP || pk == PK_QK)) return;
        KArgs ka = (KArgs)__builtin_amdgcn_kernarg_segment_ptr(); asm volatile("" : "+s"(ka));
        int t = threadIdx.x; asm volatile("" : "+v"(t));
        unsigned char* ws = ka->ws; const float* ssb = (const float*)(ws + WS_SSP);
        const float* ssq = pk == PK_G1 ? ssb + (size_t)(2 * L) * MTOK * 32 : pk == PK_UP ? ssb + (size_t)(2 * L + 1) * MTOK * 32 : ssb + (size_t)4 * MTOK * 32;
        const int ns4 = (pk == PK_UP && L == 1) ? 8 : 4, dil = gg == 0 ? 1 : (gg == 1 ? 4 : 16);
        pg8::Unit u;
        for (int i = 0; i < 8 && S.next(i, u); ++i) if (t < 256) {
            int tok;
            if (pk == PK_UP) tok = u.pm * 256 + t;
            else if (pk == PK_G1) tok = (u.pm >> 3) * 2048 + 64 * (t & 31) + (u.pm & 7) * 8 + (t >> 5);
            else tok = (u.pm >> 3) * 2048 + epi::tokmap((u.pm * 256 + t) & 2047, dil);
            rl[i * 256 + t] = rstd_tok(ssq, tok, ns4);
        }
    }
    __device__ __forceinline__ void operator()(epi::AccRef acc, const pg8::Unit& u, int ui, int wr, int wc, int fr, int fq) const {
        KArgs ka = (KArgs)__builtin_amdgcn_kernarg_segment_ptr(); asm volatile("" : "+s"(ka));
        unsigned char* ws = ka->ws; float* ssb = (float*)(ws + WS_SSP); bf16_t* xb = (bf16_t*)(ws + WS_XB);
        const int dil = gg == 0 ? 1 : (gg == 1 ? 4 : 16);
        switch (pk) {
        case PK_G1: { epi::FnetStore E{(bf16_t*)(ws + WS_GT), ssb + (size_t)(2 * L) * MTOK * 32, 4, rl}; E(acc, u, ui, wr, wc, fr, fq); } break;
        case PK_DOWN: { epi::Resid E{L == 3 ? ka->out : nullptr, xb, L < 3 ? ssb + (size_t)(2 * L + 2) * MTOK * 32 : nullptr, 0}; E(acc, u, ui, wr, wc, fr, fq); } break;
        case PK_GLU: { epi::Resid E{nullptr, xb, ssb + (size_t)3 * MTOK * 32, 1}; E(acc, u, ui, wr, wc, fr, fq); } break;
        case PK_WO: { epi::Resid E{nullptr, xb, ssb + (size_t)5 * MTOK * 32, 0}; E(acc, u, ui, wr, wc, fr, fq); } break;
        case PK_FC: { epi::Resid E{nullptr, xb, ssb + (size_t)(2 * L + 1) * MTOK * 32, 0}; E(acc, u, ui, wr, wc, fr, fq); } break;
        case PK_UP: {
            if (ui == 0 && L != 1) {
                unsigned* ctl = (unsigned*)(ws + WS_CTL);
                if (threadIdx.x == 0) XB_SPIN(xb_ld(ctl + CW_ADONE + 64 * L) < 256u, ctl + CW_BAR);
                __syncthreads();
            }
            epi::SwiGlu E{(bf16_t*)(ws + WS_HD), ssb + (size_t)(2 * L + 1) * MTOK * 32, L == 1 ? 8 : 4, rl}; E(acc, u, ui, wr, wc, fr, fq); } break;
        case PK_QK: { epi::QkNorm E{(bf16_t*)(ws + WS_QC), (bf16_t*)(ws + WS_KC), (bf16_t*)(ws + WS_VC), ssb + (size_t)4 * MTOK * 32, 4, ka->in[14] + gg * 64, ka->in[15] + gg * 64, dil, 0.125f * LOG2E, rl}; E(acc, u, ui, wr, wc, fr, fq); } break;
        case PK_S5A: { epi::StoreF32 E{(float*)(ws + WS_SBUF)}; E(acc, u, ui, wr, wc, fr, fq); } break;
        default: { epi::S5Out E{(bf16_t*)(ws + WS_YBUF), (const bf16_t*)(ws + WS_UCAT), ka->in[11]}; E(acc, u, ui, wr, wc, fr, fq); } break;
        }
    }
};

__global__ void __launch_bounds__(NTHREADS, 2) hybrid_fwd(Args args) {
    extern __shared__ __attribute__((aligned(16))) unsigned char lds_raw[];
    Frame F;
    F.lds = (LAS unsigned char*)lds_raw;
    F.tid = threadIdx.x; F.lane = F.tid & 63; F.wave = __builtin_amdgcn_readfirstlane(F.tid >> 6);
    F.G = gridDim.x; { const int bx = blockIdx.x; F.vcu = (F.G % 8 == 0) ? (bx % 8) * (F.G / 8) + bx / 8 : bx; }
    F.ka = (KArgs)__builtin_amdgcn_kernarg_segment_ptr();
    volatile LAS unsigned* MISC = (volatile LAS unsigned*)(F.lds + MISC_OFF);
    for (int u = F.tid; u < (LDS_BYTES - LDSCTL_OFF) / 4; u += NTHREADS) ((LAS unsigned*)(F.lds + LDSCTL_OFF))[u] = 0u;
    __syncthreads();
    unsigned* barw = (unsigned*)(F.ws() + WS_CTL) + CW_BAR;
    XcdBarrier bar; bar.bar = barw; bar.x = 0; bar.st = nullptr;
    const bool multi = (args.ph_hi - args.ph_lo) > 1;
    if (multi) bar = xcd_barrier_post(barw, MISC + 8);
    unsigned* gmap = (unsigned*)(F.ws() + WS_CTL) + CW_GMAP;
    if (multi && threadIdx.x == 0) (void)__hip_atomic_fetch_or(&gmap[64 * (blockIdx.x & 7)], 1u << bar.x, __ATOMIC_RELAXED, __HIP_MEMORY_SCOPE_AGENT);
    int grp_local = -1;

    int prev_kind = -1, prev_nobar = 0;
    for (int ph = args.ph_lo; ph < args.ph_hi; ++ph) {
        const PhaseDesc pd = phase_desc(ph);
        const int L = pd.layer;
        { KArgs k = (KArgs)__builtin_amdgcn_kernarg_segment_ptr(); asm volatile("" : "+s"(k)); F.ka = k; int t_ = threadIdx.x; asm volatile("" : "+v"(t_)); F.tid = t_; F.lane = t_ & 63; F.wave = __builtin_amdgcn_readfirstlane(t_ >> 6); }
        unsigned char* ws = F.ws();
        float* ssb = (float*)(ws + WS_SSP);
        bf16_t* xb = (bf16_t*)(ws + WS_XB);
        pg8::Geo g{}; EpiAny e; e.pk = pd.kind; e.L = L; e.gg = pd.g; bool is_gemm = true;
        g.rsA = g.rsB = DM * 2; g.hsA = g.hsB = 128 * DM * 2; g.tsA = g.tsB = (size_t)256 * DM * 2; g.K = DM;
        e.rl = (LAS float*)(F.lds + LDSCTL_OFF + 4096);
        switch (pd.kind) {
        case PK_G1:
            g.A = (const char*)xb; g.B = (const char*)(ws + WS_FH) + (size_t)(L == 0 ? 0 : 1) * 1024 * 256 * 2; g.nM = 64; g.nN = 4; g.modeA = 2; g.hsA = 4 * 2048;
            g.K = 256; g.kwA = 512; g.rsB = 512; g.hsB = 128 * 512; g.tsB = (size_t)256 * 512;
            break;
        case PK_FC:
            g.A = (const char*)(ws + WS_RF); g.B = (const char*)(ws + WS_WOUT) + (size_t)(L == 0 ? 0 : 1) * DM * DM * 2; g.nM = 64; g.nN = 4;
            break;
        case PK_UP:
            g.A = (const char*)xb; g.B = (const char*)(ws + WS_WUP) + (size_t)L * 2 * DFF * DM * 2; g.nM = 64; g.nN = 22;
            break;
        case PK_DOWN:
            g.A = (const char*)(ws + WS_HD); g.B = (const char*)(ws + WS_WDN) + (size_t)L * DM * DFF * 2; g.K = DFF; g.nM = 64; g.nN = 4;
            g.rsA = g.rsB = DFF * 2; g.hsA = g.hsB = 128 * DFF * 2; g.tsA = g.tsB = (size_t)256 * DFF * 2;
            break;
        case PK_S5A:
            g.A = (const char*)(ws + WS_UCAT); g.B = (const char*)(ws + WS_BCAT); g.K = 256; g.nM = 256; g.nN = 1;
            g.rsA = 1024; g.hsA = 128 * 1024; g.tsA = (size_t)256 * 1024; g.rsB = 512; g.hsB = 128 * 512; g.tsB = (size_t)256 * 512; g.bsel = 1;
            break;
        case PK_S5C:
            g.A = (const char*)(ws + WS_UCAT); g.B = (const char*)(ws + WS_ACAT); g.K = 512; g.nM = 256; g.nN = 1;
            g.rsA = 1024; g.hsA = 128 * 1024; g.tsA = (size_t)256 * 1024; g.rsB = 1024; g.hsB = 128 * 1024; g.tsB = (size_t)256 * 1024; g.bsel = 1;
            break;
        case PK_GLU:
            g.A = (const char*)(ws + WS_YBUF); g.B = (const char*)(ws + WS_WGLU); g.nM = 64; g.nN = 8;
            break;
        case PK_QK: {
            const int dil = pd.g == 0 ? 1 : (pd.g == 1 ? 4 : 16);
            g.A = (const char*)xb; g.B = (const char*)(ws + WS_WQK) + (size_t)pd.g * 3072 * DM * 2; g.nM = 64; g.nN = 12;
            g.modeA = 1; g.dil = dil; g.rsA = dil * 2048; g.hsA = dil == 16 ? 2048 : 128 * dil * 2048;
        } break;
        case PK_WO:
            g.A = (const char*)(ws + WS_OACC); g.B = (const char*)(ws + WS_WO); g.nM = 64; g.nN = 4;
            break;
        default: is_gemm = false; break;
        }
        pg8::StaticOrder S; S.init(g.nM, g.nN, F.G, (int)blockIdx.x);
        if (prev_nobar == 2) { asm volatile("s_waitcnt vmcnt(0)" ::: "memory"); __syncthreads(); }
        else if (prev_kind >= 0) {
            bool loc = prev_kind == PK_G1 || prev_kind == PK_G2 || prev_kind == PK_FC || prev_kind == PK_UP || prev_kind == PK_GLU || prev_kind == PK_QK || prev_kind == PK_ATT || prev_kind == PK_WO;
            if (loc && grp_local < 0) {
                unsigned ok = 1u;
#pragma unroll
                for (int j = 0; j < 8; ++j) { const unsigned m = xb_ld(&gmap[64 * j]); ok &= (m != 0u && (m & (m - 1u)) == 0u) ? 1u : 0u; }
                grp_local = __builtin_amdgcn_readfirstlane((int)ok);
            }
            const char* pf = nullptr; pg8::Unit u0;
            if (is_gemm && prev_kind != PK_PREP && prev_kind != PK_DOWN && S.next(0, u0)) pf = g.B + g.offB(u0);
            xcd_barrier(bar, loc && grp_local > 0, pf, g.rsB);
        }
        prev_kind = pd.kind; prev_nobar = pd.nobar;
        if (multi && threadIdx.x == 0 && (pd.kind == PK_FC || pd.kind == PK_WO)) (void)xb_add((unsigned*)(F.ws() + WS_CTL) + CW_ADONE + 64 * L, 1u);
        if (pd.kind == PK_S5A) { pg8::Unit u0; if (S.next(0, u0)) s5_gather(F, u0.pm); asm volatile("s_waitcnt vmcnt(0)" ::: "memory"); __syncthreads(); }
        if (is_gemm) {
            pg8::gemm_phase(F.lds, g, S, e);
            if (pd.kind == PK_UP) prep_background(F, L);
        }
#ifndef NO_PREP
        else if (pd.kind == PK_PREP) phase_prep(F);
#endif
#ifndef NO_S5X
        else if (pd.kind == PK_S5SCAN) { pg8::StaticOrder S; S.init(256, 1, F.G, (int)blockIdx.x); pg8::Unit u; if (S.next(0, u)) phase_s5scan(F, u.pm); }
#endif
#ifndef NO_ATTN
        else if (pd.kind == PK_ATT) phase_attn(F, pd.g);
#endif
        else if (pd.kind == PK_G2) phase_fdft(F);
        else {}
    }
}

extern "C" void kernel_launch(void* const* d_in, const int* in_sizes, int n_in, void* d_out, int out_size, void* d_ws, size_t ws_size, hipStream_t stream) {
    static int grid = 0;
    if (grid == 0) {
        if (n_in != 20 || in_sizes[0] != MTOK * DM || out_size != MTOK * DM || ws_size < WS_END) { fprintf(stderr, "kernel_launch: unexpected shapes / workspace (n_in %d, ws %zu)\n", n_in, ws_size); grid = -1; return; }
        int dev = 0, cus = 0, per_cu = 0;
        if (hipGetDevice(&dev) != hipSuccess || hipDeviceGetAttribute(&cus, hipDeviceAttributeMultiprocessorCount, dev) != hipSuccess) { grid = -1; return; }
        if (hipFuncSetAttribute((const void*)hybrid_fwd, hipFuncAttributeMaxDynamicSharedMemorySize, LDS_BYTES) != hipSuccess) { fprintf(stderr, "kernel_launch: hipFuncSetAttribute failed\n"); grid = -1; return; }
        if (hipOccupancyMaxActiveBlocksPerMultiprocessor(&per_cu, (const void*)hybrid_fwd, NTHREADS, LDS_BYTES) != hipSuccess || per_cu < 1) { fprintf(stderr, "kernel_launch: occupancy query reports %d\n", per_cu); }
        (void)hipGetLastError();
        if (cus < 256) { fprintf(stderr, "kernel_launch: built for 256 CUs with one resident workgroup each (got %d CUs); nothing launched\n", cus); grid = -1; return; }
        grid = 256;
    }
    if (grid < 0) return;
    (void)hipMemsetAsync((char*)d_ws + WS_CTL, 0, CTL_ZERO_BYTES, stream);
    Args a{};
    for (int i = 0; i < 20; ++i) a.in[i] = (const float*)d_in[i];
    a.out = (float*)d_out; a.ws = (unsigned char*)d_ws;
#if MK_ONE_LAUNCH
    a.ph_lo = 0; a.ph_hi = NPHASES;
    hipLaunchKernelGGL(hybrid_fwd, dim3(grid), dim3(NTHREADS), LDS_BYTES, stream, a);
#else
    for (int p = 0; p < NPHASES; ++p) { a.ph_lo = p; a.ph_hi = p + 1; hipLaunchKernelGGL(hybrid_fwd, dim3(grid), dim3(NTHREADS), LDS_BYTES, stream, a); }
#endif
}
```

Measured before the change: 1.836 ms.

## Use buffer loads in GEMM, keep S5 scan input in LDS, rework prep scheduling

```diff
diff --git a/kernel.hip b/kernel.hip
--- a/kernel.hip
+++ b/kernel.hip
@@ -88,14 +88,17 @@
     unsigned voffA[2], voffB[2];
 #pragma unroll
     for (int i = 0; i < 2; ++i) { int R, C; stage_rc(tid * 16 + i * 8192, R, C); voffA[i] = (g.modeA == 2 ? (unsigned)((R & 31) * 64 + (R >> 5)) * 2048u : (unsigned)R * g.rsA) + (unsigned)C * 2u; voffB[i] = (unsigned)R * g.rsB + (unsigned)C * 2u; }
-    const size_t kstep = (size_t)(BK * 2);
-    const size_t hstepA = g.hsA, hstepB = g.hsB;
+    const unsigned kstep = (unsigned)(BK * 2);
+    const unsigned hstepA = g.hsA, hstepB = g.hsB;
+    const __amdgpu_buffer_rsrc_t rsrcA = __builtin_amdgcn_make_buffer_rsrc((void*)g.A, 0, 0x7fffffff, 0x00020000);
+    const __amdgpu_buffer_rsrc_t rsrcB = __builtin_amdgcn_make_buffer_rsrc((void*)g.B, 0, 0x7fffffff, 0x00020000);
     const unsigned ldsw = (unsigned)wid * 1024u;
     const int aoff = lds_byte(wr * 64 + fr, fq * 8), boff = lds_byte(wc * 32 + fr, fq * 8);
 #define PG8_SA(b, h) (((b) * 2 + (h)) * HTB)
 #define PG8_SB(b, h) ((4 + (b) * 2 + (h)) * HTB)
-#define PG8_STAGE(bufoff, gbase, voff) do { _Pragma("unroll") for (int _i = 0; _i < 2; ++_i) \
-        __builtin_amdgcn_global_load_lds((const unsigned*)((const char*)(gbase) + (voff)[_i]), (LAS unsigned*)(lds + (bufoff) + ldsw + _i * 8192), 16, 0, 0); } while (0)
+#define PG8_STAGE(bufoff, rs_soff, voff) PG8_STAGE_(bufoff, rs_soff, voff)
+#define PG8_STAGE_(bufoff, rs, soff, voff) do { _Pragma("unroll") for (int _i = 0; _i < 2; ++_i) \
+        __builtin_amdgcn_raw_ptr_buffer_load_lds(rs, (LAS unsigned*)(lds + (bufoff) + ldsw + _i * 8192), 16, (int)(voff)[_i], (int)(soff), 0, 0); } while (0)
 #define PG8_LDA(dst, b, h) do { _Pragma("unroll") for (int m = 0; m < 4; ++m) _Pragma("unroll") for (int k = 0; k < 2; ++k) dst[m][k] = *(const LAS bf16x8*)(lds + PG8_SA(b, h) + aoff + m * 2048 + k * 1024); } while (0)
 #define PG8_LDB(dst, b, h) do { _Pragma("unroll") for (int n = 0; n < 2; ++n) _Pragma("unroll") for (int k = 0; k < 2; ++k) dst[n][k] = *(const LAS bf16x8*)(lds + PG8_SB(b, h) + boff + n * 2048 + k * 1024); } while (0)
 #define PG8_MMA(ai, bj, At, Bt) do { __builtin_amdgcn_s_setprio(1); _Pragma("unroll") for (int m = 0; m < 4; ++m) _Pragma("unroll") for (int n = 0; n < 2; ++n) _Pragma("unroll") for (int k = 0; k < 2; ++k) \
@@ -116,28 +119,28 @@
 #pragma unroll
                 for (int n = 0; n < 2; ++n) acc[a][b][m][n] = (f32x4){0.f, 0.f, 0.f, 0.f};
     bf16x8 At[4][2], B0[2][2], B1[2][2];
-    const char* cA = g.A + g.offA(cur); const char* cB = g.B + g.offB(cur);
-    PG8_STAGE(PG8_SB(0, 0), cB, voffB); PG8_STAGE(PG8_SB(0, 1), cB + hstepB, voffB); PG8_STAGE(PG8_SA(0, 0), cA, voffA); PG8_STAGE(PG8_SA(0, 1), cA + hstepA, voffA);
+    unsigned cA = (unsigned)g.offA(cur), cB = (unsigned)g.offB(cur);
+    PG8_STAGE_(PG8_SB(0, 0), rsrcB, cB, voffB); PG8_STAGE_(PG8_SB(0, 1), rsrcB, cB + hstepB, voffB); PG8_STAGE_(PG8_SA(0, 0), rsrcA, cA, voffA); PG8_STAGE_(PG8_SA(0, 1), rsrcA, cA + hstepA, voffA);
     E.pre(S);
     if (wr == 1) PG8_BAR;
     PG8_WAIT_V(2); PG8_BAR;
-    PG8_STAGE(PG8_SB(1, 0), cB + kstep, voffB); PG8_STAGE(PG8_SA(1, 0), cA + kstep, voffA); PG8_STAGE(PG8_SB(1, 1), cB + hstepB + kstep, voffB);
+    PG8_STAGE_(PG8_SB(1, 0), rsrcB, cB + kstep, voffB); PG8_STAGE_(PG8_SA(1, 0), rsrcA, cA + kstep, voffA); PG8_STAGE_(PG8_SB(1, 1), rsrcB, cB + hstepB + kstep, voffB);
     PG8_WAIT_V(6); PG8_BAR;
     for (;;) {
         const bool has_next = S.next(ui + 1, nxt);
-        const char* nA = has_next ? g.A + g.offA(nxt) : cA; const char* nB = has_next ? g.B + g.offB(nxt) : cB;
+        const unsigned nA = has_next ? (unsigned)g.offA(nxt) : cA, nB = has_next ? (unsigned)g.offB(nxt) : cB;
         for (int t = 0; t < nt; t += 2) {
             const bool last = (t == nt - 2);
-            const char* a1 = cA + (size_t)(t + 1) * kstep;
-            const char* a2 = last ? nA : cA + (size_t)(t + 2) * kstep; const char* b2 = last ? nB : cB + (size_t)(t + 2) * kstep;
-            const char* a3 = a2 + kstep; const char* b3 = b2 + kstep;
-            PG8_LDB(B0, 0, 0); PG8_LDB(B1, 0, 1); PG8_SCHED; PG8_LDA(At, 0, 0); PG8_STAGE(PG8_SA(1, 1), a1 + hstepA, voffA);
+            const unsigned a1 = cA + (unsigned)(t + 1) * kstep;
+            const unsigned a2 = last ? nA : cA + (unsigned)(t + 2) * kstep, b2 = last ? nB : cB + (unsigned)(t + 2) * kstep;
+            const unsigned a3 = a2 + kstep, b3 = b2 + kstep;
+            PG8_LDB(B0, 0, 0); PG8_LDB(B1, 0, 1); PG8_SCHED; PG8_LDA(At, 0, 0); PG8_STAGE_(PG8_SA(1, 1), rsrcA, a1 + hstepA, voffA);
             PG8_WAIT_V(8); PG8_WAIT_L(0); PG8_BAR; PG8_MMA(0, 0, At, B0); PG8_MMA(0, 1, At, B1); PG8_BAR; PG8_SCHED;
-            PG8_LDA(At, 0, 1); PG8_STAGE(PG8_SB(0, 0), b2, voffB); PG8_STAGE(PG8_SB(0, 1), b2 + hstepB, voffB); PG8_STAGE(PG8_SA(0, 0), a2, voffA);
+            PG8_LDA(At, 0, 1); PG8_STAGE_(PG8_SB(0, 0), rsrcB, b2, voffB); PG8_STAGE_(PG8_SB(0, 1), rsrcB, b2 + hstepB, voffB); PG8_STAGE_(PG8_SA(0, 0), rsrcA, a2, voffA);
             PG8_WAIT_V(8); PG8_WAIT_L(0); PG8_BAR; PG8_MMA(1, 0, At, B0); PG8_MMA(1, 1, At, B1); PG8_BAR; PG8_SCHED;
-            PG8_LDB(B0, 1, 0); PG8_LDB(B1, 1, 1); PG8_SCHED; PG8_LDA(At, 1, 0); PG8_STAGE(PG8_SA(0, 1), a2 + hstepA, voffA);
+            PG8_LDB(B0, 1, 0); PG8_LDB(B1, 1, 1); PG8_SCHED; PG8_LDA(At, 1, 0); PG8_STAGE_(PG8_SA(0, 1), rsrcA, a2 + hstepA, voffA);
             PG8_WAIT_V(8); PG8_WAIT_L(0); PG8_BAR; PG8_MMA(0, 0, At, B0); PG8_MMA(0, 1, At, B1); PG8_BAR; PG8_SCHED;
-            PG8_LDA(At, 1, 1); PG8_STAGE(PG8_SB(1, 0), b3, voffB); PG8_STAGE(PG8_SB(1, 1), b3 + hstepB, voffB); PG8_STAGE(PG8_SA(1, 0), a3, voffA);
+            PG8_LDA(At, 1, 1); PG8_STAGE_(PG8_SB(1, 0), rsrcB, b3, voffB); PG8_STAGE_(PG8_SB(1, 1), rsrcB, b3 + hstepB, voffB); PG8_STAGE_(PG8_SA(1, 0), rsrcA, a3, voffA);
             PG8_WAIT_V(8); PG8_WAIT_L(0); PG8_BAR; PG8_MMA(1, 0, At, B0); PG8_MMA(1, 1, At, B1); PG8_BAR; PG8_SCHED;
         }
         if (wr == 0) PG8_BAR;
@@ -350,6 +353,23 @@
                 for (int bj = 0; bj < 2; ++bj)
 #pragma unroll
                     for (int n = 0; n < 2; ++n) *(f32x4*)(rp + bj * 128 + n * 16) = acc[ai][bj][m][n]; }
+    }
+};
+
+constexpr int S5_LDS_ROW = 520;
+struct StoreS5Lds {
+    LAS unsigned char* lds;
+    __device__ __forceinline__ void operator()(AccRef acc, const Unit& u, int ui, int wr, int wc, int fr_, int fq_) const {
+        int fr = fr_, fq = fq_; asm volatile("" : "+v"(fr), "+v"(fq));
+        asm volatile("s_waitcnt vmcnt(0)" ::: "memory"); __syncthreads();
+#pragma unroll
+        for (int ai = 0; ai < 2; ++ai)
+#pragma unroll
+            for (int m = 0; m < 4; ++m) { LAS unsigned char* rp = lds + (ai * 128 + wr * 64 + m * 16 + fr) * S5_LDS_ROW + (wc * 32 + 4 * fq) * 2;
+#pragma unroll
+                for (int bj = 0; bj < 2; ++bj)
+#pragma unroll
+                    for (int n = 0; n < 2; ++n) { const f32x4 a = acc[ai][bj][m][n]; u32x2 w; w.x = pk2(a[0], a[1]); w.y = pk2(a[2], a[3]); *(LAS u32x2*)(rp + (bj * 128 + n * 16) * 2) = w; } }
     }
 };
 
@@ -518,25 +538,22 @@
     return cpar * 3072 + (pn >> 2) * 1024 + (4 * (pn & 3) + wc) * 64 + 32 * bj + i;
 }
 __device__ __forceinline__ int fnet_freq(int p) { return p <= 63 ? p + 1 : (p == 64 ? 0 : p); }
-struct TItem { const float* W; bf16_t* WT; const float* scale; int K, ldsrc, Nd, cmode, cpar, item, kperm; };
-__device__ __forceinline__ void ti_load(const TItem& T, int lane, f32x4 (&v)[8]) {
-    const int nblk = T.Nd / 32, kb = T.item / nblk, nb = T.item % nblk, k0 = 64 * kb, n0 = 32 * nb;
-    const int c4 = lane & 7, kr = lane >> 3, scol = colmap(n0 + 4 * c4, T.cmode, T.cpar);
-#pragma unroll
-    for (int i = 0; i < 8; ++i) { const int kd = k0 + 8 * i + kr, ks_ = T.kperm ? (kd & ~127) + fnet_freq(kd & 127) : kd; v[i] = __builtin_nontemporal_load((const f32x4*)(T.W + (size_t)ks_ * T.ldsrc + scol)); }
-}
-__device__ __forceinline__ void ti_finish(const TItem& T, int lane, const f32x4 (&v)[8], LAS float* scr) {
-    const int nblk = T.Nd / 32, kb = T.item / nblk, nb = T.item % nblk, k0 = 64 * kb, n0 = 32 * nb;
-    const int c4 = lane & 7, kr = lane >> 3, c = lane & 7;
+__device__ __forceinline__ void transpose_item(const float* W, int K, int ldsrc, bf16_t* WT, int Nd, int cmode, int cpar, const float* scale, LAS float* scr, int item, int lane, const bool kperm = false) {
+    const int nblk = Nd / 32, kb = item / nblk, nb = item % nblk, k0 = 64 * kb, n0 = 32 * nb;
+    const int c4 = lane & 7, kr = lane >> 3, scol = colmap(n0 + 4 * c4, cmode, cpar);
+    f32x4 v[8];
+#pragma unroll
+    for (int i = 0; i < 8; ++i) { const int kd = k0 + 8 * i + kr, ks_ = kperm ? (kd & ~127) + fnet_freq(kd & 127) : kd; v[i] = __builtin_nontemporal_load((const f32x4*)(W + (size_t)ks_ * ldsrc + scol)); }
+    const int c = lane & 7;
     f32x4 s0 = {1.f, 1.f, 1.f, 1.f}, s1 = s0;
-    if (T.scale) { s0 = *(const f32x4*)(T.scale + k0 + 8 * c); s1 = *(const f32x4*)(T.scale + k0 + 8 * c + 4); }
+    if (scale) { s0 = *(const f32x4*)(scale + k0 + 8 * c); s1 = *(const f32x4*)(scale + k0 + 8 * c + 4); }
 #pragma unroll
     for (int i = 0; i < 8; ++i) { LAS float* d = scr + (8 * i + kr) * 33 + 4 * c4; d[0] = v[i][0]; d[1] = v[i][1]; d[2] = v[i][2]; d[3] = v[i][3]; }
     LDS_WAIT(); asm volatile("" ::: "memory");
 #pragma unroll
     for (int j = 0; j < 4; ++j) { const int n = (lane >> 3) + 8 * j; const LAS float* s = scr + (8 * c) * 33 + n;
         u32x4 o; o.x = pk2(s[0 * 33] * s0[0], s[1 * 33] * s0[1]); o.y = pk2(s[2 * 33] * s0[2], s[3 * 33] * s0[3]); o.z = pk2(s[4 * 33] * s1[0], s[5 * 33] * s1[1]); o.w = pk2(s[6 * 33] * s1[2], s[7 * 33] * s1[3]);
-        *(GAS u32x4*)(T.WT + (size_t)(n0 + n) * T.K + k0 + 8 * c) = o; }
+        *(GAS u32x4*)(WT + (size_t)(n0 + n) * K + k0 + 8 * c) = o; }
     LDS_WAIT(); asm volatile("" ::: "memory");
 }
 
@@ -548,7 +565,7 @@
 
 __device__ __forceinline__ void s5_prep_group(Frame& F, int g) {
     LAS float* apow = (LAS float*)F.lds;
-    LAS float* bbar = apow + 2 * 17 * 64 * 2;
+    LAS float* bbar = apow + 2 * 17 * 132;
     LAS float* ccl = bbar + 2 * 64 * 16 * 2;
     LAS float* ktab = ccl + 2 * 16 * 64 * 2;
     const float* lre = F.in(4); const float* lim = F.in(5); const float* ldt = F.in(6); const float* bre = F.in(7); const float* bim = F.in(8); const float* cre = F.in(9); const float* cim = F.in(10);
@@ -559,8 +576,8 @@
         float sn, cs; sincospif(li * dt * 0.3183098861837907f, &sn, &cs);
         const float em1 = expm1f(lr * dt), mag = em1 + 1.0f, ar = mag * cs, ai = mag * sn;
         float pr = 1.0f, pi = 0.0f;
-        for (int tau = 0; tau <= 16; ++tau) { apow[((d * 17 + tau) * 64 + n) * 2] = pr; apow[((d * 17 + tau) * 64 + n) * 2 + 1] = pi; const float nr = pr * ar - pi * ai, ni = pr * ai + pi * ar; pr = nr; pi = ni; }
-        ((float*)(F.ws() + WS_AL))[ix * 2] = apow[((d * 17 + 16) * 64 + n) * 2]; ((float*)(F.ws() + WS_AL))[ix * 2 + 1] = apow[((d * 17 + 16) * 64 + n) * 2 + 1];
+        for (int tau = 0; tau <= 16; ++tau) { apow[(d * 17 + tau) * 132 + n * 2] = pr; apow[(d * 17 + tau) * 132 + n * 2 + 1] = pi; const float nr = pr * ar - pi * ai, ni = pr * ai + pi * ar; pr = nr; pi = ni; }
+        ((float*)(F.ws() + WS_AL))[ix * 2] = apow[(d * 17 + 16) * 132 + n * 2]; ((float*)(F.ws() + WS_AL))[ix * 2 + 1] = apow[(d * 17 + 16) * 132 + n * 2 + 1];
         float sh, ch; sincospif(li * dt * 0.15915494309189535f, &sh, &ch);
         const float nr = em1 * cs - 2.0f * sh * sh, ni = ai;
         const float den = lr * lr + li * li;
@@ -578,32 +595,36 @@
             const f32x2 c2 = *(const LAS f32x2*)(ccl + ((d * 16 + p) * 64 + n) * 2), b2 = *(const LAS f32x2*)(bbar + ((d * 64 + n) * 16 + q) * 2);
             const float er = c2[0] * b2[0] - c2[1] * b2[1], ei = c2[0] * b2[1] + c2[1] * b2[0];
 #pragma unroll
-            for (int tau = 0; tau < 16; ++tau) { const f32x2 a2 = *(const LAS f32x2*)(apow + ((d * 17 + tau) * 64 + n) * 2); kacc[tau] += er * a2[0] - ei * a2[1]; }
-        }
-#pragma unroll
-        for (int tau = 0; tau < 16; ++tau) ktab[((d * 16 + tau) * 16 + p) * 16 + q] = kacc[tau];
+            for (int tau = 0; tau < 16; ++tau) { const f32x2 a2 = *(const LAS f32x2*)(apow + (d * 17 + tau) * 132 + n * 2); kacc[tau] += er * a2[0] - ei * a2[1]; }
+        }
+#pragma unroll
+        for (int tau = 0; tau < 16; ++tau) ktab[(d * 16 + tau) * 257 + p * 16 + q] = kacc[tau];
     }
     __syncthreads();
     bf16_t* acat = (bf16_t*)(F.ws() + WS_ACAT) + (size_t)g * 256 * 512;
-    for (int pc = t; pc < 256 * 64; pc += NTHREADS) {
-        const int R = pc >> 6, c0 = (pc & 63) * 8, i = R >> 4, p = R & 15; float v[8];
-        if (c0 < 256) { const int j = c0 >> 4, q0 = c0 & 15;
-#pragma unroll
-            for (int e = 0; e < 8; ++e) { float s = 0.f; if (j <= i) s += ktab[((0 * 16 + (i - j)) * 16 + p) * 16 + q0 + e]; if (j >= i) s += ktab[((1 * 16 + (j - i)) * 16 + p) * 16 + q0 + e]; v[e] = s; }
-        } else { const int ci_ = c0 - 256, d = ci_ >> 7, part = (ci_ >> 6) & 1, n0 = ci_ & 63, tau = d == 0 ? i + 1 : 16 - i;
-#pragma unroll
-            for (int e = 0; e < 8; ++e) { const int n = n0 + e; const float cr = ccl[((d * 16 + p) * 64 + n) * 2], ci = ccl[((d * 16 + p) * 64 + n) * 2 + 1], ar = apow[((d * 17 + tau) * 64 + n) * 2], ai = apow[((d * 17 + tau) * 64 + n) * 2 + 1];
-                v[e] = part == 0 ? (cr * ar - ci * ai) : -(cr * ai + ci * ar); }
-        }
+    for (int pc = t; pc < 256 * 32; pc += NTHREADS) {
+        const int R = pc >> 5, c0 = (pc & 31) * 8, i = R >> 4, p = R & 15, j = c0 >> 4, q0 = c0 & 15; float v[8];
+#pragma unroll
+        for (int e = 0; e < 8; ++e) { float s = 0.f; if (j <= i) s += ktab[(0 * 16 + (i - j)) * 257 + p * 16 + q0 + e]; if (j >= i) s += ktab[(1 * 16 + (j - i)) * 257 + p * 16 + q0 + e]; v[e] = s; }
         u32x4 o; o.x = pk2(v[0], v[1]); o.y = pk2(v[2], v[3]); o.z = pk2(v[4], v[5]); o.w = pk2(v[6], v[7]);
         *(GAS u32x4*)(acat + (size_t)R * 512 + c0) = o;
+    }
+    for (int pc = t; pc < 256 * 32; pc += NTHREADS) {
+        const int R = pc >> 5, ci_ = (pc & 31) * 8, i = R >> 4, p = R & 15, d = ci_ >> 7, part = (ci_ >> 6) & 1, n0 = ci_ & 63, tau = d == 0 ? i + 1 : 16 - i; float v[8];
+        const LAS f32x4* cp = (const LAS f32x4*)(ccl + ((d * 16 + p) * 64 + n0) * 2); const LAS f32x4* ap = (const LAS f32x4*)(apow + (d * 17 + tau) * 132 + n0 * 2);
+#pragma unroll
+        for (int e2 = 0; e2 < 4; ++e2) { const f32x4 c = cp[e2], a = ap[e2];
+            v[2 * e2] = part == 0 ? (c[0] * a[0] - c[1] * a[1]) : -(c[0] * a[1] + c[1] * a[0]); v[2 * e2 + 1] = part == 0 ? (c[2] * a[2] - c[3] * a[3]) : -(c[2] * a[3] + c[3] * a[2]); }
+        u32x4 o; o.x = pk2(v[0], v[1]); o.y = pk2(v[2], v[3]); o.z = pk2(v[4], v[5]); o.w = pk2(v[6], v[7]);
+        *(GAS u32x4*)(acat + (size_t)R * 512 + 256 + ci_) = o;
     }
     bf16_t* bcat = (bf16_t*)(F.ws() + WS_BCAT) + (size_t)g * 256 * 256;
     for (int pc = t; pc < 256 * 32; pc += NTHREADS) {
         const int Rb = pc >> 5, c0 = (pc & 31) * 8, d = Rb >> 7, part = (Rb >> 6) & 1, n = Rb & 63, j = c0 >> 4, q0 = c0 & 15, tau = d == 0 ? 15 - j : j;
-        const float ar = apow[((d * 17 + tau) * 64 + n) * 2], ai = apow[((d * 17 + tau) * 64 + n) * 2 + 1]; float v[8];
-#pragma unroll
-        for (int e = 0; e < 8; ++e) { const float br = bbar[((d * 64 + n) * 16 + q0 + e) * 2], bi = bbar[((d * 64 + n) * 16 + q0 + e) * 2 + 1]; v[e] = part == 0 ? (ar * br - ai * bi) : (ar * bi + ai * br); }
+        const f32x2 a2 = *(const LAS f32x2*)(apow + (d * 17 + tau) * 132 + n * 2); const float ar = a2[0], ai = a2[1]; float v[8];
+        const LAS f32x4* bp = (const LAS f32x4*)(bbar + ((d * 64 + n) * 16 + q0) * 2);
+#pragma unroll
+        for (int e2 = 0; e2 < 4; ++e2) { const f32x4 b4 = bp[e2]; v[2 * e2] = part == 0 ? (ar * b4[0] - ai * b4[1]) : (ar * b4[1] + ai * b4[0]); v[2 * e2 + 1] = part == 0 ? (ar * b4[2] - ai * b4[3]) : (ar * b4[3] + ai * b4[2]); }
         u32x4 o; o.x = pk2(v[0], v[1]); o.y = pk2(v[2], v[3]); o.z = pk2(v[4], v[5]); o.w = pk2(v[6], v[7]);
         *(GAS u32x4*)(bcat + (size_t)Rb * 256 + c0) = o;
     }
@@ -635,67 +656,61 @@
     for (int i = t; i < 32 * 64; i += NTHREADS) { const int s1 = i >> 6, s2p = i & 63; float sn, cs; sincospif((float)(s1 * s2p) * (1.0f / 1024.0f), &sn, &cs); tw[2 * i] = cs; tw[2 * i + 1] = sn; }
 }
 
-__device__ __forceinline__ TItem prep_item(Frame& F, int set, int it) {
-    constexpr int I_UP = 16 * 176, I_DN = 44 * 32, I_QKV = 16 * 96, I_WO = 16 * 32, I_GLU = 16 * 64;
-    const int l = set; int r = it; TItem T; T.kperm = 0;
-    if (r < I_UP) { T.W = F.in(18) + (size_t)l * DM * 2 * DFF; T.K = DM; T.ldsrc = 2 * DFF; T.WT = (bf16_t*)(F.ws() + WS_WUP) + (size_t)l * 2 * DFF * DM; T.Nd = 2 * DFF; T.cmode = 1; T.cpar = DFF; T.scale = F.in(2) + l * DM; T.item = r; return T; } r -= I_UP;
-    if (r < I_DN) { T.W = F.in(19) + (size_t)l * DFF * DM; T.K = DFF; T.ldsrc = DM; T.WT = (bf16_t*)(F.ws() + WS_WDN) + (size_t)l * DM * DFF; T.Nd = DM; T.cmode = 3; T.cpar = 0; T.scale = nullptr; T.item = r; return T; } r -= I_DN;
-    if (set == 0 || set == 3) { const int js = set == 0 ? 0 : 1; T.W = F.in(3) + (size_t)js * DM * DM; T.K = DM; T.ldsrc = DM; T.WT = (bf16_t*)(F.ws() + WS_WOUT) + (size_t)js * DM * DM; T.Nd = DM; T.cmode = 3; T.cpar = 0; T.scale = nullptr; T.item = r; T.kperm = 1; return T; }
-    if (set == 1) {
-        if (r < I_GLU) { T.W = F.in(12); T.K = DM; T.ldsrc = 2 * DM; T.WT = (bf16_t*)(F.ws() + WS_WGLU); T.Nd = 2 * DM; T.cmode = 1; T.cpar = DM; T.scale = nullptr; T.item = r; return T; }
-        T.W = F.in(16); T.K = DM; T.ldsrc = DM; T.WT = (bf16_t*)(F.ws() + WS_WO); T.Nd = DM; T.cmode = 3; T.cpar = 0; T.scale = nullptr; T.item = r - I_GLU; return T; }
-    { const int g = r / I_QKV; T.W = F.in(13); T.K = DM; T.ldsrc = 9216; T.WT = (bf16_t*)(F.ws() + WS_WQK) + (size_t)g * 3072 * DM; T.Nd = 3072; T.cmode = 2; T.cpar = g; T.scale = F.in(1) + 2 * DM; T.item = r % I_QKV; return T; }
-}
 __device__ __forceinline__ void prep_transposes(Frame& F, int set, int gw, int NGW) {
     LAS float* scr = (LAS float*)(F.lds + F.wave * 16384);
     constexpr int I_UP = 16 * 176, I_DN = 44 * 32, I_QKV = 16 * 96, I_WO = 16 * 32, I_GLU = 16 * 64;
+    const int l = set;
     const int nitems = I_UP + I_DN + (set == 1 ? I_GLU + I_WO : 0) + (set == 2 ? 3 * I_QKV : 0) + ((set == 0 || set == 3) ? I_WO : 0);
-    if (gw >= nitems) return;
-    TItem T = prep_item(F, set, gw); f32x4 v[8], vn[8];
-    ti_load(T, F.lane, v);
     for (int it = gw; it < nitems; it += NGW) {
-        const bool more = it + NGW < nitems; TItem Tn = T;
-        if (more) { Tn = prep_item(F, set, it + NGW); ti_load(Tn, F.lane, vn); }
-        ti_finish(T, F.lane, v, scr);
-        if (more) { T = Tn;
-#pragma unroll
-            for (int i = 0; i < 8; ++i) v[i] = vn[i]; }
+        int r = it;
+        if (r < I_UP) { transpose_item(F.in(18) + (size_t)l * DM * 2 * DFF, DM, 2 * DFF, (bf16_t*)(F.ws() + WS_WUP) + (size_t)l * 2 * DFF * DM, 2 * DFF, 1, DFF, F.in(2) + l * DM, scr, r, F.lane); continue; } r -= I_UP;
+        if (r < I_DN) { transpose_item(F.in(19) + (size_t)l * DFF * DM, DFF, DM, (bf16_t*)(F.ws() + WS_WDN) + (size_t)l * DM * DFF, DM, 3, 0, nullptr, scr, r, F.lane); continue; } r -= I_DN;
+        if (set == 0 || set == 3) { const int js = set == 0 ? 0 : 1; transpose_item(F.in(3) + (size_t)js * DM * DM, DM, DM, (bf16_t*)(F.ws() + WS_WOUT) + (size_t)js * DM * DM, DM, 3, 0, nullptr, scr, r, F.lane, true); continue; }
+        if (set == 1) { if (r < I_GLU) transpose_item(F.in(12), DM, 2 * DM, (bf16_t*)(F.ws() + WS_WGLU), 2 * DM, 1, DM, nullptr, scr, r, F.lane); else transpose_item(F.in(16), DM, DM, (bf16_t*)(F.ws() + WS_WO), DM, 3, 0, nullptr, scr, r - I_GLU, F.lane); continue; }
+        { const int g = r / I_QKV; transpose_item(F.in(13), DM, 9216, (bf16_t*)(F.ws() + WS_WQK) + (size_t)g * 3072 * DM, 3072, 2, g, F.in(1) + 2 * DM, scr, r % I_QKV, F.lane); }
     }
 }
 __device__ __forceinline__ void prep_background(Frame& F, int L) {
     const int bb = (int)blockIdx.x - 128; if (bb < 0 || L > 2) return;
-    if (L == 0) { if (bb < 64) s5_prep_group(F, bb); else prep_transposes(F, 1, (bb - 64) * NWAVES + F.wave, 64 * NWAVES); }
+    if (L == 0) prep_transposes(F, 1, bb * NWAVES + F.wave, 128 * NWAVES);
     else prep_transposes(F, L + 1, bb * NWAVES + F.wave, 128 * NWAVES);
     if (L == 2 && bb < 32) fh_item(F, 32 + bb);
 }
 
+constexpr int PREP_NWG = 192;
+constexpr int PREP_XSPLIT = 12288;
+__device__ __forceinline__ void prep_xconv(Frame& F, int r0, int r1, int gw, int NGW) {
+    float* ss0 = (float*)(F.ws() + WS_SSP); bf16_t* xb = (bf16_t*)(F.ws() + WS_XB);
+    for (int m0 = r0 + gw; m0 < r1; m0 += 4 * NGW) {
+        f32x4 v[4][4];
+#pragma unroll
+        for (int r = 0; r < 4; ++r) { const int mr = m0 + r * NGW < r1 ? m0 + r * NGW : m0; const GAS f32x4* xr = (const GAS f32x4*)(F.in(0) + (size_t)mr * DM) + F.lane;
+#pragma unroll
+            for (int j = 0; j < 4; ++j) v[r][j] = __builtin_nontemporal_load(&xr[64 * j]); }
+#pragma unroll
+        for (int r = 0; r < 4; ++r) { const int m = m0 + r * NGW; float s = 0.f; if (m >= r1) continue;
+#pragma unroll
+            for (int j = 0; j < 4; ++j) s += (v[r][j][0] * v[r][j][0] + v[r][j][1] * v[r][j][1]) + (v[r][j][2] * v[r][j][2] + v[r][j][3] * v[r][j][3]);
+            s = wave_sum(s); if (F.lane < 16) ss0[(size_t)m * 32 + F.lane] = F.lane == 0 ? s : 0.f;
+            GAS u32x2* o8 = (GAS u32x2*)(xb + (size_t)m * DM) + F.lane;
+#pragma unroll
+            for (int j = 0; j < 4; ++j) { u32x2 w; w.x = pk2(v[r][j][0], v[r][j][1]); w.y = pk2(v[r][j][2], v[r][j][3]); o8[64 * j] = w; } } }
+}
 __device__ __forceinline__ void phase_prep(Frame& F) {
-    for (int it = F.vcu; it < 32 + 1; it += F.G) {
+    const int bx = (int)blockIdx.x;
+    if (bx >= PREP_NWG) { s5_prep_group(F, bx - PREP_NWG); prep_xconv(F, PREP_XSPLIT, MTOK, (bx - PREP_NWG) * NWAVES + F.wave, (256 - PREP_NWG) * NWAVES); return; }
+    for (int it = bx; it < 32 + 1; it += PREP_NWG) {
         if (it < 32) fh_item(F, it); else dft_tables_item(F);
     }
     __syncthreads();
     { const float* rb = F.in(17); float* bt = (float*)(F.ws() + WS_BTAB);
-      for (int i = F.vcu * NTHREADS + F.tid; i < 48 * 192; i += F.G * NTHREADS) { const int gh = i / 192, rel = i % 192 - 96, g = gh >> 4, dil = g == 0 ? 1 : (g == 1 ? 4 : 16);
+      for (int i = bx * NTHREADS + F.tid; i < 48 * 192; i += PREP_NWG * NTHREADS) { const int gh = i / 192, rel = i % 192 - 96, g = gh >> 4, dil = g == 0 ? 1 : (g == 1 ? 4 : 16);
           float gq = 0.f, gk = 0.f; for (int d = 0; d < 64; ++d) { gq = fmaxf(gq, fabsf(F.in(14)[g * 64 + d])); gk = fmaxf(gk, fabsf(F.in(15)[g * 64 + d])); }
           const float cb = 8.0f * LOG2E * gq * gk;
           bt[i] = rel == -96 ? cb : ((rel >= -64 && rel <= 64) ? rb[t5_bucket(rel * dil) * 48 + gh] * LOG2E - cb : -1e30f); } }
-    const int gw = F.vcu * NWAVES + F.wave, NGW = F.G * NWAVES;
+    const int gw = bx * NWAVES + F.wave, NGW = PREP_NWG * NWAVES;
     prep_transposes(F, 0, gw, NGW);
-    { float* ss0 = (float*)(F.ws() + WS_SSP); bf16_t* xb = (bf16_t*)(F.ws() + WS_XB);
-      for (int m0 = gw; m0 < MTOK; m0 += 4 * NGW) {
-          f32x4 v[4][4];
-#pragma unroll
-          for (int r = 0; r < 4; ++r) { const GAS f32x4* xr = (const GAS f32x4*)(F.in(0) + (size_t)(m0 + r * NGW) * DM) + F.lane;
-#pragma unroll
-              for (int j = 0; j < 4; ++j) v[r][j] = __builtin_nontemporal_load(&xr[64 * j]); }
-#pragma unroll
-          for (int r = 0; r < 4; ++r) { const int m = m0 + r * NGW; float s = 0.f;
-#pragma unroll
-              for (int j = 0; j < 4; ++j) s += (v[r][j][0] * v[r][j][0] + v[r][j][1] * v[r][j][1]) + (v[r][j][2] * v[r][j][2] + v[r][j][3] * v[r][j][3]);
-              s = wave_sum(s); if (F.lane < 16) ss0[(size_t)m * 32 + F.lane] = F.lane == 0 ? s : 0.f;
-              GAS u32x2* o8 = (GAS u32x2*)(xb + (size_t)m * DM) + F.lane;
-#pragma unroll
-              for (int j = 0; j < 4; ++j) { u32x2 w; w.x = pk2(v[r][j][0], v[r][j][1]); w.y = pk2(v[r][j][2], v[r][j][3]); o8[64 * j] = w; } } } }
+    prep_xconv(F, 0, PREP_XSPLIT, gw, NGW);
 }
 
 __device__ __forceinline__ void s5_gather(Frame& F, int pm) {
@@ -724,13 +739,13 @@
     if (F.wave >= 4) return;
     const int dir = F.wave & 1, b = 2 * (pm & 3) + (F.wave >> 1), g = pm >> 2, n = F.lane;
     const float* al = (const float*)(F.ws() + WS_AL) + ((size_t)(dir * 64 + g) * 64 + n) * 2; const float ar = al[0], ai = al[1];
-    const float* sb = (const float*)(F.ws() + WS_SBUF) + (size_t)(g * 1024 + b * 128) * 256 + dir * 128 + n;
+    const LAS unsigned char* sl = F.lds + ((F.wave >> 1) * 128) * epi::S5_LDS_ROW + (dir * 128 + n) * 2;
     bf16_t* uc = (bf16_t*)(F.ws() + WS_UCAT) + (size_t)(g * 1024 + b * 128) * 512 + 256 + dir * 128 + n;
     float hr = 0.f, hi = 0.f;
     for (int c8 = 0; c8 < 128; c8 += 8) {
         float sr[8], si[8];
 #pragma unroll
-        for (int k = 0; k < 8; ++k) { const int c = dir == 0 ? c8 + k : 127 - (c8 + k); sr[k] = sb[(size_t)c * 256]; si[k] = sb[(size_t)c * 256 + 64]; }
+        for (int k = 0; k < 8; ++k) { const int c = dir == 0 ? c8 + k : 127 - (c8 + k); sr[k] = bf2f(*(const LAS bf16_t*)(sl + c * epi::S5_LDS_ROW)); si[k] = bf2f(*(const LAS bf16_t*)(sl + c * epi::S5_LDS_ROW + 128)); }
 #pragma unroll
         for (int k = 0; k < 8; ++k) { const int c = dir == 0 ? c8 + k : 127 - (c8 + k);
             uc[(size_t)c * 512] = (bf16_t)f2bf(hr); uc[(size_t)c * 512 + 64] = (bf16_t)f2bf(hi);
@@ -819,10 +834,12 @@
 #pragma unroll
                     for (int x = 0; x < 2; ++x) {
                         const int s = s1b + x + 32 * (32 * nt + c31), tok = b * 2048 + s, tokm = b * 2048 + ((2048 - s) & 2047);
-#pragma unroll
-                        for (int u2 = 0; u2 < 2; ++u2) { const int tq = 2 * x + u2, nq = 2 * u2 + h;
-                            u32x2 wv; wv.x = pk2(acc[nt][4 * tq + 0], acc[nt][4 * tq + 1]); wv.y = pk2(acc[nt][4 * tq + 2], acc[nt][4 * tq + 3]); *(u32x2*)(rf + (size_t)tok * DM + 128 * jb + 16 * qs + 4 * nq) = wv;
-                            u32x2 wm; wm.x = pk2(acc[nt][4 * tq + 3], acc[nt][4 * tq + 2]); wm.y = pk2(acc[nt][4 * tq + 1], acc[nt][4 * tq + 0]); *(u32x2*)(rf + (size_t)tokm * DM + 128 * jb + 124 - 16 * qs - 4 * nq) = wm; }
+                        { u32x2 q0, q1; q0.x = pk2(acc[nt][8 * x + 0], acc[nt][8 * x + 1]); q0.y = pk2(acc[nt][8 * x + 2], acc[nt][8 * x + 3]); q1.x = pk2(acc[nt][8 * x + 4], acc[nt][8 * x + 5]); q1.y = pk2(acc[nt][8 * x + 6], acc[nt][8 * x + 7]);
+                          const u32x2 snd = h ? q0 : q1; u32x2 rcv; rcv.x = (unsigned)__shfl_xor((int)snd.x, 32); rcv.y = (unsigned)__shfl_xor((int)snd.y, 32);
+                          u32x4 wv; if (h == 0) { wv.x = q0.x; wv.y = q0.y; wv.z = rcv.x; wv.w = rcv.y; } else { wv.x = rcv.x; wv.y = rcv.y; wv.z = q1.x; wv.w = q1.y; }
+                          *(u32x4*)(rf + (size_t)tok * DM + 128 * jb + 16 * qs + 8 * h) = wv;
+                          u32x4 wm; wm.x = (wv.w << 16) | (wv.w >> 16); wm.y = (wv.z << 16) | (wv.z >> 16); wm.z = (wv.y << 16) | (wv.y >> 16); wm.w = (wv.x << 16) | (wv.x >> 16);
+                          *(u32x4*)(rf + (size_t)tokm * DM + 128 * jb + 120 - 16 * qs - 8 * h) = wm; }
                         if (qs == 3 && h == 1) { stash[s] = (bf16_t)f2bf(acc[nt][4 * (2 * x + 1) + 3]); stash[2048 + s] = (bf16_t)f2bf(aci[nt][4 * (2 * x + 1) + 3]); }
                     }
             }
@@ -980,7 +997,7 @@
             }
             epi::SwiGlu E{(bf16_t*)(ws + WS_HD), ssb + (size_t)(2 * L + 1) * MTOK * 32, L == 1 ? 8 : 4, rl}; E(acc, u, ui, wr, wc, fr, fq); } break;
         case PK_QK: { epi::QkNorm E{(bf16_t*)(ws + WS_QC), (bf16_t*)(ws + WS_KC), (bf16_t*)(ws + WS_VC), ssb + (size_t)4 * MTOK * 32, 4, ka->in[14] + gg * 64, ka->in[15] + gg * 64, dil, 0.125f * LOG2E, rl}; E(acc, u, ui, wr, wc, fr, fq); } break;
-        case PK_S5A: { epi::StoreF32 E{(float*)(ws + WS_SBUF)}; E(acc, u, ui, wr, wc, fr, fq); } break;
+        case PK_S5A: { epi::StoreS5Lds E{(LAS unsigned char*)rl - (LDSCTL_OFF + 4096)}; E(acc, u, ui, wr, wc, fr, fq); } break;
         default: { epi::S5Out E{(bf16_t*)(ws + WS_YBUF), (const bf16_t*)(ws + WS_UCAT), ka->in[11]}; E(acc, u, ui, wr, wc, fr, fq); } break;
         }
     }
@@ -1069,8 +1086,10 @@
         if (multi && threadIdx.x == 0 && (pd.kind == PK_FC || pd.kind == PK_WO)) (void)xb_add((unsigned*)(F.ws() + WS_CTL) + CW_ADONE + 64 * L, 1u);
         if (pd.kind == PK_S5A) { pg8::Unit u0; if (S.next(0, u0)) s5_gather(F, u0.pm); asm volatile("s_waitcnt vmcnt(0)" ::: "memory"); __syncthreads(); }
         if (is_gemm) {
+            const bool cfirst = pd.kind == PK_UP && (((int)blockIdx.x >> 3) & 1) != 0;
+            if (cfirst) { prep_background(F, L); asm volatile("s_waitcnt vmcnt(0) lgkmcnt(0)" ::: "memory"); __syncthreads(); }
             pg8::gemm_phase(F.lds, g, S, e);
-            if (pd.kind == PK_UP) prep_background(F, L);
+            if (pd.kind == PK_UP && !cfirst) prep_background(F, L);
         }
 #ifndef NO_PREP
         else if (pd.kind == PK_PREP) phase_prep(F);
```

Result: faster. 1.765 ms (-3.8%).
